# Kernel optimization log

Hardware: AMD Instinct MI355X
Metric: run time of the kernel (lower is better)

## Reference

```python
"""One inference step (DEPTH layers) of a hybrid decoder trunk: parallel sliding-window GQA with sinks + Hawk RG-LRU branches merged by per-channel sigmoid gates, followed by a squared-ReLU MLP and a per-layer input embedding.

Inputs:
  x_prompt    (BATCH, SEQ, D_MODEL)             new prompt sequences, positions 0..SEQ-1
  x_sample    (DEC_BATCH, DEC_SEQ, D_MODEL)     new tokens at positions PAST_LEN..PAST_LEN+DEC_SEQ-1
  cache_k_win (DEPTH, DEC_BATCH, WINDOW, KV_HEADS, HEAD_DIM)  last WINDOW post-QK-norm keys, oldest first
  cache_v_win (DEPTH, DEC_BATCH, WINDOW, KV_HEADS, HEAD_DIM)  last WINDOW values, oldest first
  state_conv  (DEPTH, DEC_BATCH, CONV_W-1, D_RNN)  last CONV_W-1 RG-LRU conv input rows
  state_h     (DEPTH, DEC_BATCH, D_RNN)          RG-LRU hidden state after position PAST_LEN-1
  p_prompt    (DEPTH, BATCH, SEQ, PLE_DIM), p_sample (DEPTH, DEC_BATCH, DEC_SEQ, PLE_DIM)
  weights (per-layer weights stacked on a leading DEPTH axis; rel_bias shared by all layers)

Output tuple:
  (y_prompt (BATCH, SEQ, D_MODEL),
   y_sample (DEC_BATCH, DEC_SEQ, D_MODEL),
   k_win_prompt (DEPTH, BATCH, WINDOW, KV_HEADS, HEAD_DIM),
   v_win_prompt (DEPTH, BATCH, WINDOW, KV_HEADS, HEAD_DIM),
   conv_prompt  (DEPTH, BATCH, CONV_W-1, D_RNN),
   h_prompt     (DEPTH, BATCH, D_RNN),
   k_win_sample (DEPTH, DEC_BATCH, WINDOW, KV_HEADS, HEAD_DIM),
   v_win_sample (DEPTH, DEC_BATCH, WINDOW, KV_HEADS, HEAD_DIM),
   conv_sample  (DEPTH, DEC_BATCH, CONV_W-1, D_RNN),
   h_sample     (DEPTH, DEC_BATCH, D_RNN))
"""
import math
import jax, jax.numpy as jnp
from jax import lax
import numpy as np

D_MODEL = 1024
BATCH = 8
SEQ = 2048
DEPTH = 1
DEC_BATCH = 128
DEC_SEQ = 4

N_HEADS = 8
KV_HEADS = 2
GROUP = N_HEADS // KV_HEADS
HEAD_DIM = 64
Q_W = N_HEADS * HEAD_DIM
KV_W = KV_HEADS * HEAD_DIM
WINDOW = 128
REL_BUCKETS = 32
REL_MAX_DIST = 128
D_RNN = D_MODEL
RNN_BLOCKS = 16
RNN_BS = D_RNN // RNN_BLOCKS
CONV_W = 4
RG_C = 8.0
D_FF = 4 * D_MODEL
PLE_DIM = 256
EPS = 1e-6
NEG_INF = -1e30
IN_SIZES = (Q_W, KV_W, KV_W, D_RNN, D_RNN, D_MODEL, D_MODEL)
IN_COLS = sum(IN_SIZES)
IN_SPLITS = [int(s) for s in np.cumsum(IN_SIZES)[:-1]]


def rmsnorm(x, g):
    xf = x.astype(jnp.float32)
    y = xf * lax.rsqrt(jnp.mean(xf * xf, axis=-1, keepdims=True) + EPS) * g.astype(jnp.float32)
    return y.astype(x.dtype)


def rel_bucket(dist):
    n = jnp.maximum(dist, 0)
    max_exact = REL_BUCKETS // 2
    nf = jnp.maximum(n, 1).astype(jnp.float32)
    large = max_exact + (jnp.log(nf / max_exact) / math.log(REL_MAX_DIST / max_exact)
                         * (REL_BUCKETS - max_exact)).astype(jnp.int32)
    large = jnp.minimum(large, REL_BUCKETS - 1)
    return jnp.where(n < max_exact, n, large)


def window_attend(q, k, v, key_valid, sinks, rel_bias):
    B, N, Tq, H, Dh = q.shape
    Tk = k.shape[2]
    qg = q.reshape(B, N, Tq, KV_HEADS, GROUP, Dh)
    logits = jnp.einsum('bnqkgd,bnskd->bnkgqs', qg, k).astype(jnp.float32) * (Dh ** -0.5)
    dist = jnp.arange(Tq)[:, None] + (Tk - Tq) - jnp.arange(Tk)[None, :]
    bias = rel_bias[rel_bucket(dist)].astype(jnp.float32)
    bias = jnp.transpose(bias, (2, 0, 1)).reshape(KV_HEADS, GROUP, Tq, Tk)
    mask = (dist >= 0) & (dist <= WINDOW)
    mask = mask & key_valid[:, None, None, None, :]
    logits = jnp.where(mask, logits + bias, NEG_INF)
    sink = sinks.astype(jnp.float32).reshape(KV_HEADS, GROUP, 1, 1)
    m = jnp.maximum(jnp.max(logits, axis=-1, keepdims=True), sink)
    e = jnp.exp(logits - m)
    probs = e / (jnp.sum(e, axis=-1, keepdims=True) + jnp.exp(sink - m))
    out = jnp.einsum('bnkgqs,bnskd->bnqkgd', probs.astype(v.dtype), v)
    return out.reshape(B, N, Tq, H * Dh)


def causal_conv(x, prev, w, b):
    T = x.shape[1]
    xp = jnp.concatenate([prev.astype(x.dtype), x], axis=1)
    y = b + sum(w[j] * xp[:, j:j + T] for j in range(CONV_W))
    return y, xp[:, -(CONV_W - 1):]


def rglru(x, h0, wa, ba, wx, bx, lam):
    B, T, _ = x.shape
    xb = x.reshape(B, T, RNN_BLOCKS, RNN_BS)
    r = jax.nn.sigmoid((jnp.einsum('btnd,nde->btne', xb, wa).reshape(B, T, D_RNN) + ba).astype(jnp.float32))
    i = jax.nn.sigmoid((jnp.einsum('btnd,nde->btne', xb, wx).reshape(B, T, D_RNN) + bx).astype(jnp.float32))
    log_a = -RG_C * jax.nn.softplus(-lam.astype(jnp.float32)) * r
    a = jnp.exp(log_a)
    bterm = jnp.sqrt(-jnp.expm1(2.0 * log_a)) * (i * x.astype(jnp.float32))
    bterm = bterm.at[:, 0].add(a[:, 0] * h0.astype(jnp.float32))

    def combine(c1, c2):
        a1, b1 = c1
        a2, b2 = c2
        return a1 * a2, a2 * b1 + b2

    _, h = lax.associative_scan(combine, (a, bterm), axis=1)
    return h, h[:, -1]


def layer(x, p, k_past, v_past, conv_prev, h0, rel_bias, lw):
    B, T, _ = x.shape
    xn = rmsnorm(x, lw['norm1_g'])
    proj = xn @ lw['w_in']
    q, k, v, xr, gr, ga_logit, gr_logit = jnp.split(proj, IN_SPLITS, axis=-1)
    q = rmsnorm(q.reshape(B, T, N_HEADS, HEAD_DIM), lw['q_norm_g'])
    k = rmsnorm(k.reshape(B, T, KV_HEADS, HEAD_DIM), lw['k_norm_g'])
    v = v.reshape(B, T, KV_HEADS, HEAD_DIM)
    if k_past is None:
        nb = T // WINDOW
        qb = q.reshape(B, nb, WINDOW, N_HEADS, HEAD_DIM)
        kb = k.reshape(B, nb, WINDOW, KV_HEADS, HEAD_DIM)
        vb = v.reshape(B, nb, WINDOW, KV_HEADS, HEAD_DIM)
        kk = jnp.concatenate([jnp.concatenate([jnp.zeros_like(kb[:, :1]), kb[:, :-1]], axis=1), kb], axis=2)
        vv = jnp.concatenate([jnp.concatenate([jnp.zeros_like(vb[:, :1]), vb[:, :-1]], axis=1), vb], axis=2)
        key_valid = (jnp.arange(nb)[:, None] > 0) | (jnp.arange(2 * WINDOW)[None, :] >= WINDOW)
        att = window_attend(qb, kk, vv, key_valid, lw['sinks'], rel_bias).reshape(B, T, Q_W)
        k_all, v_all = k, v
        conv_prev = jnp.zeros((B, CONV_W - 1, D_RNN), x.dtype)
        h0 = jnp.zeros((B, D_RNN), jnp.float32)
    else:
        k_all = jnp.concatenate([k_past.astype(k.dtype), k], axis=1)
        v_all = jnp.concatenate([v_past.astype(v.dtype), v], axis=1)
        key_valid = jnp.ones((1, k_all.shape[1]), bool)
        att = window_attend(q[:, None], k_all[:, None], v_all[:, None], key_valid,
                            lw['sinks'], rel_bias)[:, 0]
    new_k = k_all[:, -WINDOW:]
    new_v = v_all[:, -WINDOW:]
    xc, new_conv = causal_conv(xr, conv_prev, lw['conv_w'], lw['conv_b'])
    h, h_last = rglru(xc, h0, lw['rg_wa'], lw['rg_ba'], lw['rg_wx'], lw['rg_bx'], lw['rg_lambda'])
    rnn = (h.astype(x.dtype) * jax.nn.gelu(gr)) @ lw['w_o_rnn']
    mix = (jax.nn.sigmoid(ga_logit) * (att @ lw['w_o_attn']) + jax.nn.sigmoid(gr_logit) * rnn) @ lw['w_out']
    x = x + mix
    hmid = jax.nn.relu(rmsnorm(x, lw['norm2_g']) @ lw['w_up'])
    x = x + (hmid * hmid) @ lw['w_down']
    gate = jax.nn.sigmoid(rmsnorm(x, lw['ple_norm_g']) @ lw['w_ple_gate'])
    x = x + gate * (p.astype(x.dtype) @ lw['w_ple'])
    return x, new_k, new_v, new_conv, h_last


def setup_inputs(seed: int = 0) -> dict:
    key = jax.random.key(seed)
    ks = jax.random.split(key, 32)
    f32 = jnp.float32

    def nrm(k, shape, scale=1.0):
        return jax.random.normal(k, shape, f32) * scale

    def gain(k, n):
        return 1.0 + 0.02 * jax.random.normal(k, (DEPTH, n), f32)

    u = jax.random.uniform(ks[20], (DEPTH, D_RNN), f32, minval=0.9, maxval=0.999)
    a0 = u ** (1.0 / RG_C)
    return {
        'x_prompt': nrm(ks[0], (BATCH, SEQ, D_MODEL)),
        'x_sample': nrm(ks[1], (DEC_BATCH, DEC_SEQ, D_MODEL)),
        'cache_k_win': nrm(ks[2], (DEPTH, DEC_BATCH, WINDOW, KV_HEADS, HEAD_DIM)),
        'cache_v_win': nrm(ks[3], (DEPTH, DEC_BATCH, WINDOW, KV_HEADS, HEAD_DIM)),
        'state_conv': nrm(ks[4], (DEPTH, DEC_BATCH, CONV_W - 1, D_RNN)),
        'state_h': nrm(ks[5], (DEPTH, DEC_BATCH, D_RNN), 0.5),
        'p_prompt': nrm(ks[6], (DEPTH, BATCH, SEQ, PLE_DIM)),
        'p_sample': nrm(ks[7], (DEPTH, DEC_BATCH, DEC_SEQ, PLE_DIM)),
        'rel_bias': nrm(ks[8], (REL_BUCKETS, N_HEADS), 0.2),
        'norm1_g': gain(ks[9], D_MODEL),
        'w_in': nrm(ks[10], (DEPTH, D_MODEL, IN_COLS), D_MODEL ** -0.5),
        'q_norm_g': gain(ks[11], HEAD_DIM),
        'k_norm_g': gain(ks[12], HEAD_DIM),
        'sinks': nrm(ks[13], (DEPTH, N_HEADS), 0.5),
        'w_o_attn': nrm(ks[14], (DEPTH, Q_W, D_MODEL), Q_W ** -0.5),
        'conv_w': nrm(ks[15], (DEPTH, CONV_W, D_RNN), CONV_W ** -0.5),
        'conv_b': nrm(ks[16], (DEPTH, D_RNN), 0.02),
        'rg_wa': nrm(ks[17], (DEPTH, RNN_BLOCKS, RNN_BS, RNN_BS), RNN_BS ** -0.5),
        'rg_ba': nrm(ks[18], (DEPTH, D_RNN), 0.02),
        'rg_wx': nrm(ks[19], (DEPTH, RNN_BLOCKS, RNN_BS, RNN_BS), RNN_BS ** -0.5),
        'rg_bx': nrm(ks[21], (DEPTH, D_RNN), 0.02),
        'rg_lambda': jnp.log(a0) - jnp.log1p(-a0),
        'w_o_rnn': nrm(ks[22], (DEPTH, D_RNN, D_MODEL), D_RNN ** -0.5),
        'w_out': nrm(ks[23], (DEPTH, D_MODEL, D_MODEL), D_MODEL ** -0.5),
        'norm2_g': gain(ks[24], D_MODEL),
        'w_up': nrm(ks[25], (DEPTH, D_MODEL, D_FF), D_MODEL ** -0.5),
        'w_down': nrm(ks[26], (DEPTH, D_FF, D_MODEL), D_FF ** -0.5),
        'ple_norm_g': gain(ks[27], D_MODEL),
        'w_ple_gate': nrm(ks[28], (DEPTH, D_MODEL, D_MODEL), D_MODEL ** -0.5),
        'w_ple': nrm(ks[29], (DEPTH, PLE_DIM, D_MODEL), PLE_DIM ** -0.5),
    }


def reference(x_prompt, x_sample, cache_k_win, cache_v_win, state_conv, state_h, p_prompt, p_sample,
              rel_bias, norm1_g, w_in, q_norm_g, k_norm_g, sinks, w_o_attn, conv_w, conv_b,
              rg_wa, rg_ba, rg_wx, rg_bx, rg_lambda, w_o_rnn, w_out, norm2_g, w_up, w_down,
              ple_norm_g, w_ple_gate, w_ple):
    xp, xs = x_prompt, x_sample
    kp_l, vp_l, cp_l, hp_l, ksl, vsl, csl, hsl = [], [], [], [], [], [], [], []
    for i in range(DEPTH):
        lw = dict(norm1_g=norm1_g[i], w_in=w_in[i], q_norm_g=q_norm_g[i], k_norm_g=k_norm_g[i],
                  sinks=sinks[i], w_o_attn=w_o_attn[i], conv_w=conv_w[i], conv_b=conv_b[i],
                  rg_wa=rg_wa[i], rg_ba=rg_ba[i], rg_wx=rg_wx[i], rg_bx=rg_bx[i],
                  rg_lambda=rg_lambda[i], w_o_rnn=w_o_rnn[i], w_out=w_out[i], norm2_g=norm2_g[i],
                  w_up=w_up[i], w_down=w_down[i], ple_norm_g=ple_norm_g[i],
                  w_ple_gate=w_ple_gate[i], w_ple=w_ple[i])
        xp, kp, vp, cp, hp = layer(xp, p_prompt[i], None, None, None, None, rel_bias, lw)
        xs, kss, vss, css, hss = layer(xs, p_sample[i], cache_k_win[i], cache_v_win[i],
                                       state_conv[i], state_h[i], rel_bias, lw)
        kp_l.append(kp); vp_l.append(vp); cp_l.append(cp); hp_l.append(hp)
        ksl.append(kss); vsl.append(vss); csl.append(css); hsl.append(hss)
    return (xp, xs,
            jnp.stack(kp_l), jnp.stack(vp_l), jnp.stack(cp_l), jnp.stack(hp_l),
            jnp.stack(ksl), jnp.stack(vsl), jnp.stack(csl), jnp.stack(hsl))
```

## Files before the change

kernel.hip:

```cpp
#include <hip/hip_runtime.h>
#include <cstdio>
#include <cstdint>

#ifndef MK_LAUNCHES
#define MK_LAUNCHES 1
#endif

#define LAS __attribute__((address_space(3)))
typedef unsigned short bf16;
typedef short bf16x8 __attribute__((ext_vector_type(8)));
typedef short s16x4 __attribute__((ext_vector_type(4)));
typedef float f32x4 __attribute__((ext_vector_type(4)));
typedef unsigned u32x4 __attribute__((ext_vector_type(4)));
typedef unsigned u32x2 __attribute__((ext_vector_type(2)));
typedef __bf16 bf16v2 __attribute__((ext_vector_type(2)));

constexpr int D = 1024, SEQ = 2048, NBAT = 8, MP = NBAT * SEQ, DB = 128, DS = 4, MS = DB * DS, M = MP + MS;
constexpr int QW = 512, KVW = 128, NIN = 4864, DFF = 4096, PLE = 256;
constexpr float EPS = 1e-6f;
constexpr size_t O_Y = 0, O_KP = (size_t)M * D, O_VP = O_KP + 8 * 128 * 128, O_CP = O_VP + 8 * 128 * 128, O_HP = O_CP + 8 * 3 * 1024,
                 O_KS = O_HP + 8 * 1024, O_VS = O_KS + (size_t)128 * 128 * 128, O_CS = O_VS + (size_t)128 * 128 * 128, O_HS = O_CS + 128 * 3 * 1024;
constexpr size_t MiB = 1u << 20;
constexpr size_t WS_CTL = 0, WS_FLAGS = 49152, WS_GBAR = 65536, CTL_ZERO_BYTES = 65536 + 8 * 13824;
constexpr size_t WS_WIN = 1 * MiB, WS_WOA = 11 * MiB, WS_WOR = 12 * MiB, WS_WOUT = 14 * MiB, WS_WUP = 16 * MiB, WS_WDN = 24 * MiB, WS_WPG = 32 * MiB,
                 WS_WPLE = 34 * MiB, WS_WRGA = 34 * MiB + 512 * 1024, WS_WRGX = 34 * MiB + 640 * 1024, WS_SS2 = 35 * MiB, WS_SS3 = 37 * MiB  , WS_AGG = 39 * MiB;
constexpr size_t WS_ACT = 40 * MiB, DOM_STRIDE = 108 * MiB;
constexpr size_t WS_QA = 40 * MiB, WS_K = 57 * MiB, WS_V = 62 * MiB;
constexpr size_t WS_X1B = 40 * MiB;
constexpr size_t WS_XR = 73 * MiB, WS_G2 = 73 * MiB, WS_PE = 73 * MiB;
constexpr size_t WS_PB = 106 * MiB;
constexpr size_t WS_XN = 124 * MiB, WS_MIX = 124 * MiB, WS_HMID = 124 * MiB;
constexpr size_t WS_GR = 157 * MiB, WS_SGA = 190 * MiB, WS_SGR = 223 * MiB, WS_END = 256 * MiB;
constexpr int LDS_BYTES = 147456, MISC_OFF = 131072 + 320;

__device__ __forceinline__ unsigned pk2(float lo, float hi) { bf16v2 v; v.x = (__bf16)lo; v.y = (__bf16)hi; return __builtin_bit_cast(unsigned, v); }
__device__ __forceinline__ float bflo(unsigned w) { return __builtin_bit_cast(float, w << 16); }
__device__ __forceinline__ float bfhi(unsigned w) { return __builtin_bit_cast(float, w & 0xffff0000u); }
__device__ __forceinline__ float fexp(float x) { return __builtin_amdgcn_exp2f(x * 1.44269504089f); }
__device__ __forceinline__ float fsigmoid(float x) { return __builtin_amdgcn_rcpf(1.0f + fexp(-x)); }
__device__ __forceinline__ f32x4 fsigmoid4(f32x4 x) { return (f32x4){fsigmoid(x[0]), fsigmoid(x[1]), fsigmoid(x[2]), fsigmoid(x[3])}; }
__device__ __forceinline__ float fgelu(float x) { const float u = x * x; return x * fsigmoid(x * (1.5957691216f + 0.0713548163f * u)); }
__device__ __forceinline__ float wave_sum(float v) {
#pragma unroll
    for (int o = 1; o < 64; o <<= 1) v += __shfl_xor(v, o);
    return v;
}
#define NT_LD(p) __builtin_nontemporal_load(p)
#define NT_ST(v, p) __builtin_nontemporal_store((v), (p))
__device__ __forceinline__ int lane_fresh() { int l; asm volatile("v_mbcnt_lo_u32_b32 %0, -1, 0\n\tv_mbcnt_hi_u32_b32 %0, -1, %0" : "=v"(l)); return l; }
#define LDS_WAIT() asm volatile("s_waitcnt lgkmcnt(0)" ::: "memory")
#define VM_WAIT() asm volatile("s_waitcnt vmcnt(0)" ::: "memory")
#define MFMA16(a, b, c) __builtin_amdgcn_mfma_f32_16x16x32_bf16((a), (b), (c), 0, 0, 0)

#define XB_TMO      128
#define XB_XCNT(j)  (256  + 64 * (j))
#define XB_XSUB(j)  (1280 + 64 * (j))
#define XB_XGEN(j)  (2304 + 64 * (j))
#define XB_TOP      3328
#define XB_TOPGEN   3392
#define XCD_BAR_WORDS 3456
#define XB_SPIN_CAP (1u << 18)
__device__ __forceinline__ unsigned xb_ld(unsigned* p)              { return __hip_atomic_load(p, __ATOMIC_RELAXED, __HIP_MEMORY_SCOPE_AGENT); }
__device__ __forceinline__ unsigned xb_add(unsigned* p, unsigned v) { return __hip_atomic_fetch_add(p, v, __ATOMIC_RELAXED, __HIP_MEMORY_SCOPE_AGENT); }
__device__ __forceinline__ unsigned xb_xcc_id() { return (unsigned)__builtin_amdgcn_s_getreg((3 << 11) | 20) & 0xFu; }
#define XB_SPIN(cond, bar) do { unsigned _sp = 0; while (cond) { __builtin_amdgcn_s_sleep(1); \
    if ((++_sp & 255u) == 0u) { if (xb_ld(&(bar)[XB_TMO])) break; if (_sp > XB_SPIN_CAP) { atomicAdd(&(bar)[XB_TMO], 1u); break; } } } } while (0)
__device__ __forceinline__ void xcd_barrier_post(unsigned* bar, int wid) { if (wid == 0 && lane_fresh() == 0) (void)xb_add(&bar[XB_XCNT(xb_xcc_id())], 1u); }
__device__ __forceinline__ void xcd_barrier_complete(unsigned* bar, unsigned x, unsigned& nloc, unsigned& nx, unsigned G) {
    unsigned sum, cnt, mine, sp = 0u;
    for (;;) {
        sum = 0u; cnt = 0u; mine = 0u;
#pragma unroll
        for (unsigned j = 0; j < 16; ++j) { const unsigned c = xb_ld(&bar[XB_XCNT(j)]); sum += c; cnt += (c > 0u) ? 1u : 0u; mine = (j == x) ? c : mine; }
        if (sum == G) break;
        __builtin_amdgcn_s_sleep(1);
        if ((++sp & 255u) == 0u) { if (xb_ld(&bar[XB_TMO])) break; if (sp > XB_SPIN_CAP) { atomicAdd(&bar[XB_TMO], 1u); break; } }
    }
    nloc = mine > 0u ? mine : 1u; nx = cnt > 0u ? cnt : 1u;
}
__device__ __forceinline__ void xcd_barrier(unsigned* bar, volatile LAS unsigned* st, unsigned ng, int wid, bool inner = false) {
    asm volatile("s_waitcnt vmcnt(0)" ::: "memory");
    __syncthreads();
    if (wid == 0 && lane_fresh() == 0) {
        const unsigned x = xb_xcc_id();
        __builtin_amdgcn_s_waitcnt(0);
        unsigned nloc = st[0], nx = st[1];
        if (nloc == 0u) { xcd_barrier_complete(bar, x, nloc, nx, ng); st[0] = nloc; st[1] = nx; }
        const unsigned k = st[2]; st[2] = k + 1u;
        const unsigned old = xb_add(&bar[XB_XSUB(x)], 1u);
        const unsigned gen = old / nloc;
        if (old + 1u == (gen + 1u) * nloc) {
            if (inner && nx == 1u) asm volatile("buffer_inv sc1\n\ts_waitcnt vmcnt(0)" ::: "memory");
            else asm volatile("buffer_wbl2 sc1\n\tbuffer_inv sc1\n\ts_waitcnt vmcnt(0)" ::: "memory");
            const unsigned og = xb_add(&bar[XB_TOP], 1u);
            const unsigned tg = og / nx;
            if (og + 1u == (tg + 1u) * nx) { xb_add(&bar[XB_TOPGEN], 1u); asm volatile("s_waitcnt vmcnt(0)" ::: "memory"); }
            else XB_SPIN(xb_ld(&bar[XB_TOPGEN]) == k, bar);
        } else {
            __builtin_amdgcn_fence(__ATOMIC_ACQUIRE, "agent");
            asm volatile("s_waitcnt vmcnt(0)" ::: "memory");
            XB_SPIN(xb_ld(&bar[XB_TOPGEN]) == k, bar);
        }
    }
    __syncthreads();
}

struct Args { const float* in[30]; float* out; unsigned char* ws; int ph_lo, ph_hi; };
template <int I> __device__ __forceinline__ const float* karg() {
    const float* p;
    asm volatile("s_load_dwordx2 %0, %1, %2\n\ts_waitcnt lgkmcnt(0)" : "=s"(p) : "s"(__builtin_amdgcn_kernarg_segment_ptr()), "n"(I * 8) : "memory");
    return p;
}
enum In { I_XP = 0, I_XS = 1, I_CK = 2, I_CV = 3, I_SCONV = 4, I_SH = 5, I_PP = 6, I_PS = 7, I_RELB = 8, I_N1G = 9, I_WIN = 10, I_QG = 11, I_KG = 12, I_SINKS = 13, I_WOA = 14, I_CONVW = 15, I_CONVB = 16,
          I_RGWA = 17, I_RGBA = 18, I_RGWX = 19, I_RGBX = 20, I_RGLAM = 21, I_WOR = 22, I_WOUT = 23, I_N2G = 24, I_WUP = 25, I_WDN = 26, I_PNG = 27, I_WPG = 28, I_WPLE = 29, I_OUT = 30, I_WS = 31 };
struct Ctx { float* out; unsigned char* ws; unsigned char* wd; const float* p0; const float* p1; int G, c, dom; };
#define WSP(T, off) ((T*)(C.ws + (off)))
constexpr size_t GRP_STRIDE = DOM_STRIDE / 4;
__device__ __forceinline__ int row_grp(int l) { return l < 8192 ? (l >> 11) : ((l - 8192) >> 6); }
__device__ __forceinline__ int row_loc(int l) { return l < 8192 ? (l & 2047) : 2048 + ((l - 8192) & 63); }
#define WSG(T, off, lrow) ((T*)(C.wd + (size_t)row_grp(lrow) * GRP_STRIDE + ((off) - WS_ACT) / 8))
#define LR(m) ((m) < MP ? (m) - 8192 * C.dom : (m) - (MP + 256 * C.dom - 8192))

constexpr int BM = 256, BK = 64, HALF = 128, HTB = HALF * BK * 2, NXCD = 8, WGM = 8;
__device__ __forceinline__ int lds_byte(int r, int c) { const int st = (r >> 4) * 2 + (c >> 5), rr = r & 15, cc = c & 31, ob = rr * 64 + cc * 2; return st * 1024 + (ob ^ (((ob >> 9) & 1) << 5)); }
__device__ __forceinline__ void stage_rc(int b, int& R, int& C) { const int st = b / 1024, sb = b % 1024, swz = sb ^ (((sb >> 9) & 1) << 5); R = (st >> 1) * 16 + swz / 64; C = (st & 1) * 32 + (swz % 64) / 2; }
__device__ __forceinline__ int perm32(int rho) { const int n = rho >> 4, i = rho & 15; return 8 * (i >> 2) + 4 * n + (i & 3); }

enum Kind { K_IN = 0, K_ATT = 1, K_RNN = 2, K_OUT = 3, K_PE = 4, K_UP = 5, K_DOWN = 6, K_PLE = 7, K_ATTS = 8, K_RNNS = 9 };
enum Phase { PH_IN = 1, PH_P2 = 2, PH_MIX = 3, PH_OUT = 4, PH_UP = 5, PH_DOWN = 6, PH_PLE = 7 };
struct Unit { const char* A; const char* B; int K; int kind; int row0; int lrow0; int col0; };

__device__ __forceinline__ void tile_order(int L, int nM, int nN, int& pm, int& pn) {
    constexpr int NX = 4;
    const int nwg = nM * nN; int wgid = L;
    { const int q = nwg / NX, r = nwg % NX, xcd = wgid % NX, off = wgid / NX; wgid = (xcd < r ? xcd * (q + 1) : r * (q + 1) + (xcd - r) * q) + off; }
    const int nig = WGM * nN, gid = wgid / nig, fm = gid * WGM, gsz = (nM - fm) < WGM ? (nM - fm) : WGM;
    pm = fm + ((wgid % nig) % gsz); pn = (wgid % nig) / gsz;
}
template <int PH> struct Sched {
    int G, c, dom; const char* ws; const char* wd;
    __device__ __forceinline__ bool next(int i, Unit& u) const {
        int pmd, pn;
        if constexpr (PH == PH_IN) {
            if (G == 128) {
                const int k = c & 3, j = c >> 2;
                const bool donor = (k == 1 && j >= 26 && j <= 28) || (k == 2 && j == 24), recv = (k == 1 && j >= 29) || (k == 2 && j == 29);
                if (i > 4) return false;
                int off = 32 * i + j;
                if (donor) { if (i == 4) return false; if (i == 3) off = 128 + j; }
                else if (recv) { if (i == 4) off = 96 + (k == 1 ? j - 3 : 24); }
                else if (off >= (k < 3 ? 157 : 156)) return false;
                if (off < 152) { pmd = 8 * k + (off & 7); pn = off >> 3; } else { pmd = 32; pn = 5 * k + (off - 152); }
            } else { const int L = i * G + c; if (L >= 33 * 19) return false; tile_order(L, 33, 19, pmd, pn); } }
        else if constexpr (PH == PH_MIX) { const int L = (i >> 1) * G + c; if (L >= 128) return false; tile_order(L, 32, 4, pmd, pn); }
        else if constexpr (PH == PH_OUT) { const int n1 = c < 128 ? (128 - c + G - 1) / G : 0; const int L = (i < n1 ? i : i - n1) * G + c; if (i >= n1 && L >= 128) return false; tile_order(L, 32, 4, pmd, pn); }
        else if constexpr (PH == PH_UP) { const int L = i * G + c; if (L >= 32 * 16) return false; tile_order(L, 32, 16, pmd, pn); }
        else { const int L = i * G + c; if (L >= 128) return false; tile_order(L, 32, 4, pmd, pn); }
        const int pm = pmd < 32 ? dom * 32 + pmd : 64 + dom;
        if constexpr (PH == PH_IN) { u.A = pmd < 32 ? wd + (size_t)(pmd >> 3) * GRP_STRIDE + (WS_XN - WS_ACT) / 8 + (size_t)(pmd & 7) * 256 * 1024 * 2 : wd + (WS_XN - WS_ACT) / 8 + (size_t)2048 * 1024 * 2;     u.B = ws + WS_WIN + (size_t)pn * 256 * 1024 * 2; u.K = 1024; u.kind = K_IN; }
        else if constexpr (PH == PH_MIX) {
            if ((i & 1) == 0) { u.A = wd + (size_t)(pmd >> 3) * GRP_STRIDE + (WS_QA - WS_ACT) / 8 + (size_t)(pmd & 7) * 256 * 512 * 2; u.B = ws + WS_WOA + (size_t)pn * 256 * 512 * 2; u.K = 512; u.kind = K_ATT; }
            else { u.A = wd + (size_t)(pmd >> 3) * GRP_STRIDE + (WS_GR - WS_ACT) / 8 + (size_t)(pmd & 7) * 256 * 1024 * 2; u.B = ws + WS_WOR + (size_t)pn * 256 * 1024 * 2; u.K = 1024; u.kind = K_RNN; } }
        else if constexpr (PH == PH_OUT) { const int n1 = c < 128 ? (128 - c + G - 1) / G : 0;
            if (i < n1) { u.A = wd + (size_t)(pmd >> 3) * GRP_STRIDE + (WS_MIX - WS_ACT) / 8 + (size_t)(pmd & 7) * 256 * 1024 * 2; u.B = ws + WS_WOUT + (size_t)pn * 256 * 1024 * 2; u.K = 1024; u.kind = K_OUT; }
            else { u.A = wd + (size_t)(pmd >> 3) * GRP_STRIDE + (WS_PB - WS_ACT) / 8 + (size_t)(pmd & 7) * 256 * 256 * 2; u.B = ws + WS_WPLE + (size_t)pn * 256 * 256 * 2; u.K = 256; u.kind = K_PE; } }
        else if constexpr (PH == PH_UP) { u.A = wd + (size_t)(pmd >> 3) * GRP_STRIDE + (WS_X1B - WS_ACT) / 8 + (size_t)(pmd & 7) * 256 * 1024 * 2; u.B = ws + WS_WUP + (size_t)pn * 256 * 1024 * 2; u.K = 1024; u.kind = K_UP; }
        else if constexpr (PH == PH_DOWN) { u.A = wd + (size_t)(pmd >> 3) * GRP_STRIDE + (WS_HMID - WS_ACT) / 8 + (size_t)(pmd & 7) * 256 * 4096 * 2; u.B = ws + WS_WDN + (size_t)pn * 256 * 4096 * 2; u.K = 4096; u.kind = K_DOWN; }
        else { u.A = wd + (size_t)(pmd >> 3) * GRP_STRIDE + (WS_X1B - WS_ACT) / 8 + (size_t)(pmd & 7) * 256 * 1024 * 2; u.B = ws + WS_WPG + (size_t)pn * 256 * 1024 * 2; u.K = 1024; u.kind = K_PLE; }
        u.row0 = pm * 256; u.lrow0 = pmd * 256; u.col0 = pn * 256; return true;
    }
};

__device__ __forceinline__ void st_bf16x8(bf16* p, const f32x4& a, const f32x4& b) { u32x4 w; w.x = pk2(a[0], a[1]); w.y = pk2(a[2], a[3]); w.z = pk2(b[0], b[1]); w.w = pk2(b[2], b[3]); *(u32x4*)p = w; }
__device__ __forceinline__ void st_bf16x8_wt(const Ctx& C, bf16* p, const f32x4& a, const f32x4& b) { u32x4 w; w.x = pk2(a[0], a[1]); w.y = pk2(a[2], a[3]); w.z = pk2(b[0], b[1]); w.w = pk2(b[2], b[3]);
    __builtin_amdgcn_raw_buffer_store_b128(w, __builtin_amdgcn_make_buffer_rsrc(C.wd, (short)0, 0x7fffffff, 0x00020000), (unsigned)((unsigned char*)p - C.wd), 0, 16); }
__device__ __forceinline__ void ld_bf16x8(const bf16* p, f32x4& a, f32x4& b) { const u32x4 w = *(const u32x4*)p; a = (f32x4){bflo(w.x), bfhi(w.x), bflo(w.y), bfhi(w.y)}; b = (f32x4){bflo(w.z), bfhi(w.z), bflo(w.w), bfhi(w.w)}; }
__device__ __forceinline__ float row_ss(const f32x4 (&v)[2][2]) {
    float s = 0.f;
#pragma unroll
    for (int bj = 0; bj < 2; ++bj)
#pragma unroll
        for (int n = 0; n < 2; ++n) s += (v[bj][n][0] * v[bj][n][0] + v[bj][n][1] * v[bj][n][1]) + (v[bj][n][2] * v[bj][n][2] + v[bj][n][3] * v[bj][n][3]);
    s += __shfl_xor(s, 16); s += __shfl_xor(s, 32); return s;
}
__device__ __forceinline__ float rstd_of(float ss) { return __builtin_amdgcn_rsqf(ss * (1.0f / 1024.0f) + EPS); }
template <int KIND>
__device__ __forceinline__ void epi_row(const Ctx& C, int rowu, int fr, int c64, int fq, f32x4 (&v)[2][2]) {
    const int lru = LR(rowu);
    const unsigned l512 = (unsigned)(fr * QW + 8 * fq), l128 = (unsigned)(fr * KVW + 8 * fq), l1k = (unsigned)(fr * D + 8 * fq), l4k = (unsigned)(fr * DFF + 8 * fq);
#define ST_IN(p_, a_, b_) do { if (rowu >= MP) st_bf16x8_wt(C, p_, a_, b_); else st_bf16x8(p_, a_, b_); } while (0)
    if constexpr (KIND == K_IN) {
        if (c64 < 768) {
            if (c64 < 640) {
                const float sc = __builtin_amdgcn_rsqf(row_ss(v) * (1.0f / 64.0f) + EPS) * (c64 < 512 ? 0.125f : 1.0f);
                const float* g = (c64 < 512 ? C.p0 : C.p1) + (unsigned)(8 * fq);
#pragma unroll
                for (int bj = 0; bj < 2; ++bj) { const f32x4 g0 = *(const f32x4*)(g + 32 * bj), g1 = *(const f32x4*)(g + 32 * bj + 4); v[bj][0] = v[bj][0] * g0 * sc; v[bj][1] = v[bj][1] * g1 * sc; }
            }
            if (c64 < 512) {
                bf16* ub = WSG(bf16, WS_QA, lru) + (size_t)row_loc(lru) * QW + c64;
#pragma unroll
                for (int bj = 0; bj < 2; ++bj) ST_IN(ub + l512 + 32 * bj, v[bj][0], v[bj][1]);
            } else {
                const bool isk = c64 < 640; const int ccu = c64 - (isk ? 512 : 640);
                bf16* ub = WSG(bf16, isk ? WS_K : WS_V, lru) + (size_t)row_loc(lru) * KVW + ccu;
#pragma unroll
                for (int bj = 0; bj < 2; ++bj) ST_IN(ub + l128 + 32 * bj, v[bj][0], v[bj][1]);
                if (rowu < MP) { const int b = rowu >> 11, tu = rowu & 2047;
                    if (tu >= SEQ - 128) { float* w = C.out + (isk ? O_KP : O_VP) + ((size_t)(b * 128 + tu - (SEQ - 128)) * 128 + ccu) + l128;
#pragma unroll
                        for (int bj = 0; bj < 2; ++bj) { *(f32x4*)(w + 32 * bj) = v[bj][0]; *(f32x4*)(w + 32 * bj + 4) = v[bj][1]; } } }
                else { const int bu = (rowu - MP) >> 2;
                    float* w = C.out + (isk ? O_KS : O_VS) + ((size_t)(bu * 128 + 124) * 128 + ccu) + (unsigned)((fr >> 2) * 16384 + (fr & 3) * 128 + 8 * fq);
#pragma unroll
                    for (int bj = 0; bj < 2; ++bj) { *(f32x4*)(w + 32 * bj) = v[bj][0]; *(f32x4*)(w + 32 * bj + 4) = v[bj][1]; } }
            }
        } else if (c64 < 1792) {
            const int ccu = c64 - 768;
            bf16* ub = WSG(bf16, WS_XR, lru) + (size_t)row_loc(lru) * D + ccu;
#pragma unroll
            for (int bj = 0; bj < 2; ++bj) ST_IN(ub + l1k + 32 * bj, v[bj][0], v[bj][1]);
            if (rowu < MP) { const int b = rowu >> 11, tu = rowu & 2047;
                if (tu == SEQ - 16 && fr >= 13) { float* w = C.out + O_CP + ((size_t)(b * 3 - 13) * D + ccu) + l1k;
#pragma unroll
                    for (int bj = 0; bj < 2; ++bj) { *(f32x4*)(w + 32 * bj) = v[bj][0]; *(f32x4*)(w + 32 * bj + 4) = v[bj][1]; } } }
            else { const int bu = (rowu - MP) >> 2;
                if ((fr & 3) >= 1) { float* w = C.out + O_CS + ((size_t)(bu * 3 - 1) * D + ccu) + (unsigned)((fr >> 2) * 3 * D + (fr & 3) * D + 8 * fq);
#pragma unroll
                    for (int bj = 0; bj < 2; ++bj) { *(f32x4*)(w + 32 * bj) = v[bj][0]; *(f32x4*)(w + 32 * bj + 4) = v[bj][1]; } } }
        } else {
            const bool isg = c64 < 2816; size_t off; int ccu;
            if (isg) { off = WS_GR; ccu = c64 - 1792; } else if (c64 < 3840) { off = WS_SGA; ccu = c64 - 2816; } else { off = WS_SGR; ccu = c64 - 3840; }
            bf16* ub = WSG(bf16, off, lru) + (size_t)row_loc(lru) * D + ccu;
#pragma unroll
            for (int bj = 0; bj < 2; ++bj) {
#pragma unroll
                for (int n = 0; n < 2; ++n)
#pragma unroll
                    for (int j = 0; j < 4; ++j) v[bj][n][j] = isg ? fgelu(v[bj][n][j]) : v[bj][n][j];
                ST_IN(ub + l1k + 32 * bj, v[bj][0], v[bj][1]); }
        }
#undef ST_IN
    } else if constexpr (KIND == K_ATT) {
        const bf16* ua = WSG(const bf16, WS_SGA, lru) + (size_t)row_loc(lru) * D + c64; bf16* ug = WSG(bf16, WS_G2, lru) + (size_t)row_loc(lru) * D + c64;
#pragma unroll
        for (int bj = 0; bj < 2; ++bj) { f32x4 a0, a1; ld_bf16x8(ua + l1k + 32 * bj, a0, a1); st_bf16x8(ug + l1k + 32 * bj, v[bj][0] * fsigmoid4(a0), v[bj][1] * fsigmoid4(a1)); }
    } else if constexpr (KIND == K_RNN) {
        const bf16* ur = WSG(const bf16, WS_SGR, lru) + (size_t)row_loc(lru) * D + c64; const bf16* ug = WSG(const bf16, WS_G2, lru) + (size_t)row_loc(lru) * D + c64; bf16* um = WSG(bf16, WS_MIX, lru) + (size_t)row_loc(lru) * D + c64;
#pragma unroll
        for (int bj = 0; bj < 2; ++bj) { f32x4 r0, r1, g0, g1; ld_bf16x8(ur + l1k + 32 * bj, r0, r1); ld_bf16x8(ug + l1k + 32 * bj, g0, g1); st_bf16x8(um + l1k + 32 * bj, g0 + v[bj][0] * fsigmoid4(r0), g1 + v[bj][1] * fsigmoid4(r1)); }
    } else if constexpr (KIND == K_ATTS) {
        const bf16* ua = WSG(const bf16, WS_SGA, lru) + (size_t)row_loc(lru) * D + c64; const bf16* ur = WSG(const bf16, WS_SGR, lru) + (size_t)row_loc(lru) * D + c64;
#pragma unroll
        for (int bj = 0; bj < 2; ++bj) { f32x4 a0, a1, r0, r1; ld_bf16x8(ua + l1k + 32 * bj, a0, a1); ld_bf16x8(ur + l1k + 32 * bj, r0, r1);
#pragma unroll
            for (int j = 0; j < 4; ++j) { v[bj][0][j] *= (1.f + fexp(-r0[j])) * __builtin_amdgcn_rcpf(1.f + fexp(-a0[j])); v[bj][1][j] *= (1.f + fexp(-r1[j])) * __builtin_amdgcn_rcpf(1.f + fexp(-a1[j])); } }
    } else if constexpr (KIND == K_RNNS) {
        const bf16* ur = WSG(const bf16, WS_SGR, lru) + (size_t)row_loc(lru) * D + c64; bf16* um = WSG(bf16, WS_MIX, lru) + (size_t)row_loc(lru) * D + c64;
#pragma unroll
        for (int bj = 0; bj < 2; ++bj) { f32x4 r0, r1; ld_bf16x8(ur + l1k + 32 * bj, r0, r1); st_bf16x8(um + l1k + 32 * bj, v[bj][0] * fsigmoid4(r0), v[bj][1] * fsigmoid4(r1)); }
    } else if constexpr (KIND == K_OUT || KIND == K_DOWN) {
        bf16* ub = WSG(bf16, WS_X1B, lru) + (size_t)row_loc(lru) * D + c64;
        if constexpr (KIND == K_OUT) {
            const float* src = (rowu < MP ? C.p0 + (size_t)rowu * D : C.p1 + (size_t)(rowu - MP) * D) + c64 + l1k;
#pragma unroll
            for (int bj = 0; bj < 2; ++bj) { v[bj][0] += *(const f32x4*)(src + 32 * bj); v[bj][1] += *(const f32x4*)(src + 32 * bj + 4); }
        } else {
#pragma unroll
            for (int bj = 0; bj < 2; ++bj) { f32x4 x0, x1; ld_bf16x8(ub + l1k + 32 * bj, x0, x1); v[bj][0] += x0; v[bj][1] += x1; }
        }
#pragma unroll
        for (int bj = 0; bj < 2; ++bj) st_bf16x8(ub + l1k + 32 * bj, v[bj][0], v[bj][1]);
        const float ss = row_ss(v);
        if (fq == 0) unsafeAtomicAdd(WSP(float, (KIND == K_OUT) ? WS_SS2 : WS_SS3) + rowu + fr, ss);
    } else if constexpr (KIND == K_PE) {
        bf16* ub = WSG(bf16, WS_PE, lru) + (size_t)row_loc(lru) * D + c64;
#pragma unroll
        for (int bj = 0; bj < 2; ++bj) st_bf16x8(ub + l1k + 32 * bj, v[bj][0], v[bj][1]);
    } else if constexpr (KIND == K_UP) {
        const float rs = rstd_of((WSP(const float, WS_SS2) + rowu)[fr]);
        bf16* ub = WSG(bf16, WS_HMID, lru) + (size_t)row_loc(lru) * DFF + c64;
#pragma unroll
        for (int bj = 0; bj < 2; ++bj) {
#pragma unroll
            for (int n = 0; n < 2; ++n)
#pragma unroll
                for (int j = 0; j < 4; ++j) { const float h = fmaxf(v[bj][n][j] * rs, 0.f); v[bj][n][j] = h * h; }
            st_bf16x8(ub + l4k + 32 * bj, v[bj][0], v[bj][1]); }
    } else {
        const float rs = rstd_of((WSP(const float, WS_SS3) + rowu)[fr]);
        float* dst = C.out + (size_t)rowu * D + c64 + l1k;
        const bf16* up = WSG(const bf16, WS_PE, lru) + (size_t)row_loc(lru) * D + c64; const bf16* ux = WSG(const bf16, WS_X1B, lru) + (size_t)row_loc(lru) * D + c64;
#pragma unroll
        for (int bj = 0; bj < 2; ++bj) { f32x4 p0, p1, y0, y1; ld_bf16x8(up + l1k + 32 * bj, p0, p1); ld_bf16x8(ux + l1k + 32 * bj, y0, y1);
#pragma unroll
            for (int j = 0; j < 4; ++j) { y0[j] += fsigmoid(v[bj][0][j] * rs) * p0[j]; y1[j] += fsigmoid(v[bj][1][j] * rs) * p1[j]; }
            *(f32x4*)(dst + 32 * bj) = y0; *(f32x4*)(dst + 32 * bj + 4) = y1; }
    }
}
template <int KIND>
__device__ __forceinline__ void epi_unit(const Ctx& C, f32x4 (&acc)[2][2][4][2], const Unit& u, int wr, int wc, int fr, int fq) {
    constexpr bool SW = (KIND != K_IN);
    const int c64 = u.col0 + 64 * wc + (SW ? 32 * wr : 0), sgn = (SW && wr) ? -32 : 32;
    const unsigned l1k = (unsigned)(fr * D + 8 * fq), l4k = (unsigned)(fr * DFF + 8 * fq);
#define ROWU(r) (u.row0 + ((r) >> 2) * HALF + wr * 64 + ((r) & 3) * 16)
#define LROWU(r) (u.lrow0 + ((r) >> 2) * HALF + wr * 64 + ((r) & 3) * 16)
#define ACC(r, bj, n) acc[(r) >> 2][bj][(r) & 3][n]
#define ZERO(r) do { ACC(r, 0, 0) = (f32x4){0.f, 0.f, 0.f, 0.f}; ACC(r, 0, 1) = (f32x4){0.f, 0.f, 0.f, 0.f}; ACC(r, 1, 0) = (f32x4){0.f, 0.f, 0.f, 0.f}; ACC(r, 1, 1) = (f32x4){0.f, 0.f, 0.f, 0.f}; } while (0)
    if constexpr (KIND == K_IN) {
#pragma unroll
        for (int r = 0; r < 8; ++r) { f32x4 v[2][2] = {{ACC(r, 0, 0), ACC(r, 0, 1)}, {ACC(r, 1, 0), ACC(r, 1, 1)}}; epi_row<KIND>(C, ROWU(r), fr, c64, fq, v); ZERO(r); }
    } else if constexpr (KIND == K_PE) {
#pragma unroll
        for (int r = 0; r < 8; ++r) {
#pragma unroll
            for (int bj = 0; bj < 2; ++bj) st_bf16x8(WSG(bf16, WS_PE, LROWU(r)) + (size_t)row_loc(LROWU(r)) * D + c64 + l1k + bj * sgn, ACC(r, bj, 0), ACC(r, bj, 1));
            ZERO(r); }
    } else if constexpr (KIND == K_ATT) {
        u32x4 a[8][2];
#pragma unroll
        for (int r = 0; r < 8; ++r)
#pragma unroll
            for (int bj = 0; bj < 2; ++bj) a[r][bj] = *(const u32x4*)(WSG(const bf16, WS_SGA, LROWU(r)) + (size_t)row_loc(LROWU(r)) * D + c64 + l1k + bj * sgn);
#pragma unroll
        for (int r = 0; r < 8; ++r) {
#pragma unroll
            for (int bj = 0; bj < 2; ++bj) { const u32x4 w = a[r][bj];
                st_bf16x8(WSG(bf16, WS_G2, LROWU(r)) + (size_t)row_loc(LROWU(r)) * D + c64 + l1k + bj * sgn, ACC(r, bj, 0) * fsigmoid4((f32x4){bflo(w.x), bfhi(w.x), bflo(w.y), bfhi(w.y)}), ACC(r, bj, 1) * fsigmoid4((f32x4){bflo(w.z), bfhi(w.z), bflo(w.w), bfhi(w.w)})); }
            ZERO(r); }
    } else if constexpr (KIND == K_RNN) {
#pragma unroll
        for (int b4 = 0; b4 < 8; b4 += 4) {
            u32x4 g[4][2], s[4][2];
#pragma unroll
            for (int q = 0; q < 4; ++q)
#pragma unroll
                for (int bj = 0; bj < 2; ++bj) { g[q][bj] = *(const u32x4*)(WSG(const bf16, WS_G2, LROWU(b4 + q)) + (size_t)row_loc(LROWU(b4 + q)) * D + c64 + l1k + bj * sgn); s[q][bj] = *(const u32x4*)(WSG(const bf16, WS_SGR, LROWU(b4 + q)) + (size_t)row_loc(LROWU(b4 + q)) * D + c64 + l1k + bj * sgn); }
#pragma unroll
            for (int q = 0; q < 4; ++q) { const int r = b4 + q;
#pragma unroll
                for (int bj = 0; bj < 2; ++bj) { const u32x4 gw = g[q][bj], sw = s[q][bj];
                    st_bf16x8(WSG(bf16, WS_MIX, LROWU(r)) + (size_t)row_loc(LROWU(r)) * D + c64 + l1k + bj * sgn,
                              (f32x4){bflo(gw.x), bfhi(gw.x), bflo(gw.y), bfhi(gw.y)} + ACC(r, bj, 0) * fsigmoid4((f32x4){bflo(sw.x), bfhi(sw.x), bflo(sw.y), bfhi(sw.y)}),
                              (f32x4){bflo(gw.z), bfhi(gw.z), bflo(gw.w), bfhi(gw.w)} + ACC(r, bj, 1) * fsigmoid4((f32x4){bflo(sw.z), bfhi(sw.z), bflo(sw.w), bfhi(sw.w)})); }
                ZERO(r); }
            asm volatile("" ::: "memory");
        }
    } else if constexpr (KIND == K_OUT) {
#pragma unroll
        for (int b4 = 0; b4 < 8; b4 += 4) {
            f32x4 x[4][2][2];
#pragma unroll
            for (int q = 0; q < 4; ++q) { const int rowu = ROWU(b4 + q); const float* src = (rowu < MP ? C.p0 + (size_t)rowu * D : C.p1 + (size_t)(rowu - MP) * D) + c64 + l1k;
#pragma unroll
                for (int bj = 0; bj < 2; ++bj) { x[q][bj][0] = NT_LD((const f32x4*)(src + bj * sgn)); x[q][bj][1] = NT_LD((const f32x4*)(src + bj * sgn + 4)); } }
#pragma unroll
            for (int q = 0; q < 4; ++q) { const int r = b4 + q; f32x4 v[2][2];
#pragma unroll
                for (int bj = 0; bj < 2; ++bj) { v[bj][0] = ACC(r, bj, 0) + x[q][bj][0]; v[bj][1] = ACC(r, bj, 1) + x[q][bj][1]; st_bf16x8(WSG(bf16, WS_X1B, LROWU(r)) + (size_t)row_loc(LROWU(r)) * D + c64 + l1k + bj * sgn, v[bj][0], v[bj][1]); }
                const float ss = row_ss(v);
                if (fq == 0) unsafeAtomicAdd(WSP(float, WS_SS2) + ROWU(r) + fr, ss);
                ZERO(r); }
            asm volatile("" ::: "memory");
        }
    } else if constexpr (KIND == K_UP) {
        float rs[8];
#pragma unroll
        for (int r = 0; r < 8; ++r) rs[r] = (WSP(const float, WS_SS2) + ROWU(r))[fr];
#pragma unroll
        for (int r = 0; r < 8; ++r) { const float k = rstd_of(rs[r]);
#pragma unroll
            for (int bj = 0; bj < 2; ++bj) { f32x4 h0 = ACC(r, bj, 0) * k, h1 = ACC(r, bj, 1) * k;
#pragma unroll
                for (int j = 0; j < 4; ++j) { const float a = fmaxf(h0[j], 0.f), b = fmaxf(h1[j], 0.f); h0[j] = a * a; h1[j] = b * b; }
                st_bf16x8(WSG(bf16, WS_HMID, LROWU(r)) + (size_t)row_loc(LROWU(r)) * DFF + c64 + l4k + bj * sgn, h0, h1); }
            ZERO(r); }
    } else if constexpr (KIND == K_DOWN) {
        u32x4 x[8][2];
#pragma unroll
        for (int r = 0; r < 8; ++r)
#pragma unroll
            for (int bj = 0; bj < 2; ++bj) x[r][bj] = *(const u32x4*)(WSG(const bf16, WS_X1B, LROWU(r)) + (size_t)row_loc(LROWU(r)) * D + c64 + l1k + bj * sgn);
#pragma unroll
        for (int r = 0; r < 8; ++r) { f32x4 v[2][2];
#pragma unroll
            for (int bj = 0; bj < 2; ++bj) { const u32x4 w = x[r][bj]; v[bj][0] = ACC(r, bj, 0) + (f32x4){bflo(w.x), bfhi(w.x), bflo(w.y), bfhi(w.y)}; v[bj][1] = ACC(r, bj, 1) + (f32x4){bflo(w.z), bfhi(w.z), bflo(w.w), bfhi(w.w)};
                st_bf16x8(WSG(bf16, WS_X1B, LROWU(r)) + (size_t)row_loc(LROWU(r)) * D + c64 + l1k + bj * sgn, v[bj][0], v[bj][1]); }
            const float ss = row_ss(v);
            if (fq == 0) unsafeAtomicAdd(WSP(float, WS_SS3) + ROWU(r) + fr, ss);
            ZERO(r); }
    } else {
#pragma unroll
        for (int b4 = 0; b4 < 8; b4 += 4) {
            u32x4 p[4][2], x[4][2]; float rs[4];
#pragma unroll
            for (int q = 0; q < 4; ++q) { rs[q] = (WSP(const float, WS_SS3) + ROWU(b4 + q))[fr];
#pragma unroll
                for (int bj = 0; bj < 2; ++bj) { p[q][bj] = NT_LD((const u32x4*)(WSG(const bf16, WS_PE, LROWU(b4 + q)) + (size_t)row_loc(LROWU(b4 + q)) * D + c64 + l1k + bj * sgn)); x[q][bj] = *(const u32x4*)(WSG(const bf16, WS_X1B, LROWU(b4 + q)) + (size_t)row_loc(LROWU(b4 + q)) * D + c64 + l1k + bj * sgn); } }
#pragma unroll
            for (int q = 0; q < 4; ++q) { const int r = b4 + q; const float k = rstd_of(rs[q]); float* dst = C.out + (size_t)ROWU(r) * D + c64 + l1k;
#pragma unroll
                for (int bj = 0; bj < 2; ++bj) { const u32x4 pw = p[q][bj], xw = x[q][bj];
                    f32x4 y0 = (f32x4){bflo(xw.x), bfhi(xw.x), bflo(xw.y), bfhi(xw.y)}, y1 = (f32x4){bflo(xw.z), bfhi(xw.z), bflo(xw.w), bfhi(xw.w)};
                    const f32x4 p0 = (f32x4){bflo(pw.x), bfhi(pw.x), bflo(pw.y), bfhi(pw.y)}, p1 = (f32x4){bflo(pw.z), bfhi(pw.z), bflo(pw.w), bfhi(pw.w)};
#pragma unroll
                    for (int j = 0; j < 4; ++j) { y0[j] += fsigmoid(ACC(r, bj, 0)[j] * k) * p0[j]; y1[j] += fsigmoid(ACC(r, bj, 1)[j] * k) * p1[j]; }
                    NT_ST(y0, (f32x4*)(dst + bj * sgn)); NT_ST(y1, (f32x4*)(dst + bj * sgn + 4)); }
                ZERO(r); }
            asm volatile("" ::: "memory");
        }
    }
#undef ROWU
#undef LROWU
#undef ACC
#undef ZERO
}

struct XLoad { u32x4 a, b; f32x4 x0, x1; float rs; };
template <int KIND>
__device__ __forceinline__ void epi_extra_load(const Ctx& C, XLoad& xl, const Unit& u, int wr, int wc, int fr, int fq) {
    const int pmd = u.lrow0 >> 8, lsu = 8192 + 8 * pmd, gsu = MP + 256 * C.dom + 8 * pmd, cx = u.col0 + 64 * wc + 32 * wr;
    const unsigned l1k = (unsigned)(fr * D + 8 * fq);
    xl.a = (u32x4){0u, 0u, 0u, 0u}; xl.b = (u32x4){0u, 0u, 0u, 0u}; xl.x0 = (f32x4){0.f, 0.f, 0.f, 0.f}; xl.x1 = (f32x4){0.f, 0.f, 0.f, 0.f}; xl.rs = 0.f;
    if (fr < 8) {
        if constexpr (KIND == K_ATT) { xl.a = *(const u32x4*)(WSG(const bf16, WS_SGA, lsu) + (size_t)row_loc(lsu) * D + cx + l1k); xl.b = *(const u32x4*)(WSG(const bf16, WS_SGR, lsu) + (size_t)row_loc(lsu) * D + cx + l1k); }
        else if constexpr (KIND == K_RNN) { xl.b = *(const u32x4*)(WSG(const bf16, WS_SGR, lsu) + (size_t)row_loc(lsu) * D + cx + l1k); }
        else if constexpr (KIND == K_OUT) { const float* s = C.p1 + (size_t)(gsu - MP) * D + cx + l1k; xl.x0 = NT_LD((const f32x4*)s); xl.x1 = NT_LD((const f32x4*)(s + 4)); }
        else if constexpr (KIND == K_UP) { xl.rs = (WSP(const float, WS_SS2) + gsu)[fr]; }
        else if constexpr (KIND == K_DOWN) { xl.a = *(const u32x4*)(WSG(const bf16, WS_X1B, lsu) + (size_t)row_loc(lsu) * D + cx + l1k); }
        else if constexpr (KIND == K_PLE) { xl.rs = (WSP(const float, WS_SS3) + gsu)[fr]; xl.a = *(const u32x4*)(WSG(const bf16, WS_X1B, lsu) + (size_t)row_loc(lsu) * D + cx + l1k); xl.b = NT_LD((const u32x4*)(WSG(const bf16, WS_PE, lsu) + (size_t)row_loc(lsu) * D + cx + l1k)); }
    }
}
#define UNPK_LO(q_) ((f32x4){bflo((q_).x), bfhi((q_).x), bflo((q_).y), bfhi((q_).y)})
#define UNPK_HI(q_) ((f32x4){bflo((q_).z), bfhi((q_).z), bflo((q_).w), bfhi((q_).w)})
template <int KIND>
__device__ __forceinline__ void epi_extra(const Ctx& C, f32x4 (&ax)[2], const XLoad& xl, const Unit& u, int wr, int wc, int fr, int fq) {
    const int pmd = u.lrow0 >> 8, lsu = 8192 + 8 * pmd, gsu = MP + 256 * C.dom + 8 * pmd, cx = u.col0 + 64 * wc + 32 * wr;
    const unsigned l1k = (unsigned)(fr * D + 8 * fq), l4k = (unsigned)(fr * DFF + 8 * fq);
    const bool ok = fr < 8;
    if constexpr (KIND == K_ATT) {
        const f32x4 a0 = UNPK_LO(xl.a), a1 = UNPK_HI(xl.a), r0 = UNPK_LO(xl.b), r1 = UNPK_HI(xl.b);
#pragma unroll
        for (int j = 0; j < 4; ++j) { ax[0][j] *= (1.f + fexp(-r0[j])) * __builtin_amdgcn_rcpf(1.f + fexp(-a0[j])); ax[1][j] *= (1.f + fexp(-r1[j])) * __builtin_amdgcn_rcpf(1.f + fexp(-a1[j])); }
        return;
    } else if constexpr (KIND == K_RNN) {
        if (ok) st_bf16x8(WSG(bf16, WS_MIX, lsu) + (size_t)row_loc(lsu) * D + cx + l1k, ax[0] * fsigmoid4(UNPK_LO(xl.b)), ax[1] * fsigmoid4(UNPK_HI(xl.b)));
    } else if constexpr (KIND == K_OUT || KIND == K_DOWN) {
        f32x4 v0, v1;
        if constexpr (KIND == K_OUT) { v0 = ax[0] + xl.x0; v1 = ax[1] + xl.x1; } else { v0 = ax[0] + UNPK_LO(xl.a); v1 = ax[1] + UNPK_HI(xl.a); }
        if (ok) st_bf16x8(WSG(bf16, WS_X1B, lsu) + (size_t)row_loc(lsu) * D + cx + l1k, v0, v1);
        float ss = (v0[0] * v0[0] + v0[1] * v0[1]) + (v0[2] * v0[2] + v0[3] * v0[3]) + (v1[0] * v1[0] + v1[1] * v1[1]) + (v1[2] * v1[2] + v1[3] * v1[3]);
        ss += __shfl_xor(ss, 16); ss += __shfl_xor(ss, 32);
        if (ok && fq == 0) unsafeAtomicAdd(WSP(float, (KIND == K_OUT) ? WS_SS2 : WS_SS3) + gsu + fr, ss);
    } else if constexpr (KIND == K_PE) {
        if (ok) st_bf16x8(WSG(bf16, WS_PE, lsu) + (size_t)row_loc(lsu) * D + cx + l1k, ax[0], ax[1]);
    } else if constexpr (KIND == K_UP) {
        const float k = rstd_of(xl.rs); f32x4 h0 = ax[0] * k, h1 = ax[1] * k;
#pragma unroll
        for (int j = 0; j < 4; ++j) { const float a = fmaxf(h0[j], 0.f), b = fmaxf(h1[j], 0.f); h0[j] = a * a; h1[j] = b * b; }
        if (ok) st_bf16x8(WSG(bf16, WS_HMID, lsu) + (size_t)row_loc(lsu) * DFF + cx + l4k, h0, h1);
    } else {
        const float k = rstd_of(xl.rs); f32x4 y0 = UNPK_LO(xl.a), y1 = UNPK_HI(xl.a); const f32x4 p0 = UNPK_LO(xl.b), p1 = UNPK_HI(xl.b);
#pragma unroll
        for (int j = 0; j < 4; ++j) { y0[j] += fsigmoid(ax[0][j] * k) * p0[j]; y1[j] += fsigmoid(ax[1][j] * k) * p1[j]; }
        if (ok) { float* dst = C.out + (size_t)gsu * D + cx + l1k; NT_ST(y0, (f32x4*)dst); NT_ST(y1, (f32x4*)(dst + 4)); }
    }
    ax[0] = (f32x4){0.f, 0.f, 0.f, 0.f}; ax[1] = (f32x4){0.f, 0.f, 0.f, 0.f};
}
#undef UNPK_LO
#undef UNPK_HI

template <int PH>
__device__ __forceinline__ int gemm_phase(LAS unsigned char* lds, const Ctx& C, int wid) {
    const int lane = lane_fresh(), tid = wid * 64 + lane, wr = wid >> 2, wc = wid & 3, fr = lane & 15, fq = lane >> 4;
    Sched<PH> S; S.G = C.G; S.c = C.c; S.dom = C.dom; S.ws = (const char*)C.ws; S.wd = (const char*)C.wd;
#define STAGE_IDS() int sRa[2], sRb[2], sC[2], xRC; { const int sl = lane_fresh(), stid = wid * 64 + sl; \
        _Pragma("unroll") for (int i = 0; i < 2; ++i) { int R, Cc; stage_rc(stid * 16 + i * 8192, R, Cc); sRa[i] = R; sRb[i] = 64 * (R >> 5) + perm32(R & 31); sC[i] = Cc; } \
        const int L = wid * 256 + sl * 4, st = L >> 10, sb = L & 1023, ob = sb ^ (((sb >> 9) & 1) << 5); xRC = (((ob >> 6) & 7) << 8) | (st * 32 + (ob & 63) / 2); }
    const size_t kstep = (size_t)(BK * 2);
    const unsigned ldsw = (unsigned)wid * 1024u;
    const int aoff = lds_byte(wr * 64 + fr, fq * 8), boff = lds_byte(wc * 32 + fr, fq * 8), xoffr = lds_byte(fr, fq * 8);
    constexpr bool XT = (PH != PH_IN);
    constexpr int XA_OFF = 131072 + 4096;
    const int boff0 = boff + (XT ? wr * HTB : 0), boff1 = boff + (XT ? (wr ^ 1) * HTB : HTB);
    const unsigned xldsw = (unsigned)wid * 256u;
#define PG8_XSTAGE(b, gbase, v) do { if constexpr (XT) __builtin_amdgcn_global_load_lds((const unsigned*)((const char*)(gbase) + (v)), (LAS unsigned*)(lds + XA_OFF + (b) * 2048 + xldsw), 4, 0, 0); } while (0)
#define PG8_LDX(b) do { if constexpr (XT) { Xt[0] = *(const LAS bf16x8*)(lds + XA_OFF + (b) * 2048 + xoffr); Xt[1] = *(const LAS bf16x8*)(lds + XA_OFF + (b) * 2048 + xoffr + 1024); } } while (0)
#define PG8_XMMA() do { if constexpr (XT) { __builtin_amdgcn_s_setprio(1); \
        _Pragma("unroll") for (int n = 0; n < 2; ++n) _Pragma("unroll") for (int k = 0; k < 2; ++k) accx[n] = __builtin_amdgcn_mfma_f32_16x16x32_bf16(B0[n][k], Xt[k], accx[n], 0, 0, 0); \
        __builtin_amdgcn_s_setprio(0); } } while (0)
#define XVOFF(u) ((unsigned)((xRC >> 8) * (u).K + (xRC & 255)) * 2u + (unsigned)((2048 - 248 * (((u).lrow0 >> 8) & 7)) * (u).K * 2))
#define PG8_SA(b, h) (((b) * 2 + (h)) * HTB)
#define PG8_SB(b, h) ((4 + (b) * 2 + (h)) * HTB)
#define PG8_STAGE(bufoff, gbase, v0, d1) do {   \
        __builtin_amdgcn_global_load_lds((const unsigned*)((const char*)(gbase) + (v0)), (LAS unsigned*)(lds + (bufoff) + ldsw), 16, 0, 0); \
        __builtin_amdgcn_global_load_lds((const unsigned*)((const char*)(gbase) + (d1) + (v0)), (LAS unsigned*)(lds + (bufoff) + ldsw + 8192), 16, 0, 0); } while (0)
#define PG8_LDA(dst, b, h) do { _Pragma("unroll") for (int m = 0; m < 4; ++m) _Pragma("unroll") for (int k = 0; k < 2; ++k) dst[m][k] = *(const LAS bf16x8*)(lds + PG8_SA(b, h) + aoff + m * 2048 + k * 1024); } while (0)
#define PG8_LDB(dst, b, h) do { _Pragma("unroll") for (int n = 0; n < 2; ++n) _Pragma("unroll") for (int k = 0; k < 2; ++k) dst[n][k] = *(const LAS bf16x8*)(lds + PG8_SB(b, 0) + ((h) ? boff1 : boff0) + n * 2048 + k * 1024); } while (0)
#define PG8_MMA(ai, bj, At, Bt) do { __builtin_amdgcn_s_setprio(1); _Pragma("unroll") for (int m = 0; m < 4; ++m) _Pragma("unroll") for (int n = 0; n < 2; ++n) _Pragma("unroll") for (int k = 0; k < 2; ++k) \
        acc[ai][bj][m][n] = __builtin_amdgcn_mfma_f32_16x16x32_bf16(Bt[n][k], At[m][k], acc[ai][bj][m][n], 0, 0, 0); __builtin_amdgcn_s_setprio(0); } while (0)
#define PG8_WAIT_V(n) asm volatile("s_waitcnt vmcnt(" #n ")" ::: "memory")
#define PG8_WAIT_LOOP() do { if constexpr (XT) PG8_WAIT_V(9); else PG8_WAIT_V(8); } while (0)
#define PG8_WAIT_L(n) asm volatile("s_waitcnt lgkmcnt(" #n ")" ::: "memory")
#define PG8_BAR __builtin_amdgcn_s_barrier()
#define PG8_SCHED __builtin_amdgcn_sched_barrier(0)
    Unit cur, nxt; int ui = 0, nsamp = 0;
    if (!S.next(0, cur)) return 0;
    f32x4 acc[2][2][4][2];
#pragma unroll
    for (int a = 0; a < 2; ++a)
#pragma unroll
        for (int b = 0; b < 2; ++b)
#pragma unroll
            for (int m = 0; m < 4; ++m)
#pragma unroll
                for (int n = 0; n < 2; ++n) acc[a][b][m][n] = (f32x4){0.f, 0.f, 0.f, 0.f};
    bf16x8 At[4][2], B0[2][2], B1[2][2], Xt[2];
    f32x4 accx[2] = {(f32x4){0.f, 0.f, 0.f, 0.f}, (f32x4){0.f, 0.f, 0.f, 0.f}};
    const char* cA = cur.A; const char* cB = cur.B; unsigned vX, vA0, vB0;
    { STAGE_IDS(); vX = XVOFF(cur); vA0 = (unsigned)(sRa[0] * cur.K + sC[0]) * 2u; vB0 = (unsigned)(sRb[0] * cur.K + sC[0]) * 2u; }
    unsigned hA = (PH == PH_IN && cur.lrow0 == 8192) ? (unsigned)(2 * GRP_STRIDE) : (unsigned)(HALF * cur.K * 2), hB = (unsigned)(32 * cur.K * 2);
    PG8_XSTAGE(0, cA, vX);
    PG8_STAGE(PG8_SB(0, 0), cB, vB0, hB * 4u); PG8_STAGE(PG8_SB(0, 1), cB + hB, vB0, hB * 4u); PG8_STAGE(PG8_SA(0, 0), cA, vA0, hA >> 1); PG8_STAGE(PG8_SA(0, 1), cA + hA, vA0, hA >> 1);
    if (wr == 1) PG8_BAR;
    PG8_WAIT_V(2); PG8_BAR;
    PG8_STAGE(PG8_SB(1, 0), cB + kstep, vB0, hB * 4u); PG8_STAGE(PG8_SA(1, 0), cA + kstep, vA0, hA >> 1); PG8_STAGE(PG8_SB(1, 1), cB + hB + kstep, vB0, hB * 4u);
    PG8_WAIT_V(6); PG8_BAR;
    for (;;) {
        const bool has_next = S.next(ui + 1, nxt);
        const char* nA = has_next ? nxt.A : cA; const char* nB = has_next ? nxt.B : cB; const int nK = has_next ? nxt.K : cur.K;
        unsigned nvX, nvA0, nvB0;
        { STAGE_IDS(); nvX = has_next ? XVOFF(nxt) : vX; nvA0 = (unsigned)(sRa[0] * nK + sC[0]) * 2u; nvB0 = (unsigned)(sRb[0] * nK + sC[0]) * 2u; }
        const unsigned nhA = (PH == PH_IN && has_next && nxt.lrow0 == 8192) ? (unsigned)(2 * GRP_STRIDE) : (unsigned)(HALF * nK * 2), nhB = (unsigned)(32 * nK * 2);
        const int nt = cur.K / BK;
        for (int t = 0; t < nt; t += 2) {
            const bool last = (t == nt - 2);
            const char* a1 = cA + (size_t)(t + 1) * kstep;
            const char* a2 = last ? nA : cA + (size_t)(t + 2) * kstep; const char* b2 = last ? nB : cB + (size_t)(t + 2) * kstep;
            const char* a3 = a2 + kstep; const char* b3 = b2 + kstep;
            const unsigned xA0 = last ? nvA0 : vA0, xB0 = last ? nvB0 : vB0;
            const unsigned xhA = last ? nhA : hA, xhB = last ? nhB : hB;
            const unsigned xvX = last ? nvX : vX;
            PG8_LDB(B0, 0, 0); PG8_LDB(B1, 0, 1); PG8_SCHED; PG8_LDA(At, 0, 0); PG8_STAGE(PG8_SA(1, 1), a1 + hA, vA0, hA >> 1); PG8_XSTAGE(1, a1, vX);
            PG8_WAIT_LOOP(); PG8_WAIT_L(0); PG8_BAR; PG8_MMA(0, 0, At, B0); PG8_MMA(0, 1, At, B1); PG8_BAR; PG8_SCHED;
            PG8_LDA(At, 0, 1); PG8_LDX(0); PG8_STAGE(PG8_SB(0, 0), b2, xB0, xhB * 4u); PG8_STAGE(PG8_SB(0, 1), b2 + xhB, xB0, xhB * 4u); PG8_STAGE(PG8_SA(0, 0), a2, xA0, xhA >> 1);
            PG8_WAIT_LOOP(); PG8_WAIT_L(0); PG8_BAR; PG8_MMA(1, 0, At, B0); PG8_MMA(1, 1, At, B1); PG8_XMMA(); PG8_BAR; PG8_SCHED;
            PG8_LDB(B0, 1, 0); PG8_LDB(B1, 1, 1); PG8_SCHED; PG8_LDA(At, 1, 0); PG8_STAGE(PG8_SA(0, 1), a2 + xhA, xA0, xhA >> 1); PG8_XSTAGE(0, a2, xvX);
            PG8_WAIT_LOOP(); PG8_WAIT_L(0); PG8_BAR; PG8_MMA(0, 0, At, B0); PG8_MMA(0, 1, At, B1); PG8_BAR; PG8_SCHED;
            PG8_LDA(At, 1, 1); PG8_LDX(1); PG8_STAGE(PG8_SB(1, 0), b3, xB0, xhB * 4u); PG8_STAGE(PG8_SB(1, 1), b3 + xhB, xB0, xhB * 4u); PG8_STAGE(PG8_SA(1, 0), a3, xA0, xhA >> 1);
            PG8_WAIT_LOOP(); PG8_WAIT_L(0); PG8_BAR; PG8_MMA(1, 0, At, B0); PG8_MMA(1, 1, At, B1); PG8_XMMA(); PG8_BAR; PG8_SCHED;
        }
        if (wr == 0) PG8_BAR;
        const int el = lane_fresh(), efr = el & 15, efq = el >> 4;
#define EPI(KIND) do { XLoad xl; epi_extra_load<KIND>(C, xl, cur, wr, wc, efr, efq); epi_unit<KIND>(C, acc, cur, wr, wc, efr, efq); epi_extra<KIND>(C, accx, xl, cur, wr, wc, efr, efq); } while (0)
        if constexpr (PH == PH_IN) epi_unit<K_IN>(C, acc, cur, wr, wc, efr, efq);
        else if constexpr (PH == PH_MIX) { if (cur.kind == K_ATT) EPI(K_ATT); else EPI(K_RNN); }
        else if constexpr (PH == PH_OUT) { if (cur.kind == K_OUT) EPI(K_OUT); else EPI(K_PE); }
        else if constexpr (PH == PH_UP) EPI(K_UP);
        else if constexpr (PH == PH_DOWN) EPI(K_DOWN);
        else EPI(K_PLE);
#undef EPI
        if constexpr (PH == PH_IN) nsamp += (cur.lrow0 == 8192) ? 1 : 0;
        if (!has_next) break;
        cur = nxt; cA = nA; cB = nB; vX = nvX; ++ui; vA0 = nvA0; vB0 = nvB0; hA = nhA; hB = nhB;
        if (wr == 1) PG8_BAR;
    }
    PG8_WAIT_V(0);
    PG8_BAR;
    return nsamp;
#undef STAGE_IDS
#undef PG8_XSTAGE
#undef PG8_LDX
#undef PG8_XMMA
#undef XVOFF
#undef PG8_WAIT_LOOP
#undef PG8_SA
#undef PG8_SB
#undef PG8_STAGE
#undef PG8_LDA
#undef PG8_LDB
#undef PG8_MMA
#undef PG8_WAIT_V
#undef PG8_WAIT_L
#undef PG8_BAR
#undef PG8_SCHED
}

__device__ __forceinline__ void p0_transpose_item(const float* W, int K, int N, bf16* WT, const float* gain, LAS float* scr, int item, int lane) {
    const int nblk = N / 32, kb = item / nblk, nb = item % nblk, k0 = 64 * kb, n0 = 32 * nb;
    const int kl = lane >> 3, n4 = (lane & 7) * 4;
    f32x4 w[8]; float g[8];
#pragma unroll
    for (int i = 0; i < 8; ++i) { w[i] = NT_LD((const f32x4*)(W + (size_t)(k0 + kl + 8 * i) * N + n0 + n4)); g[i] = gain ? gain[k0 + kl + 8 * i] : 1.f; }
#pragma unroll
    for (int i = 0; i < 8; ++i) { LAS float* s = scr + (kl + 8 * i) * 33 + n4; s[0] = w[i][0] * g[i]; s[1] = w[i][1] * g[i]; s[2] = w[i][2] * g[i]; s[3] = w[i][3] * g[i]; }
    LDS_WAIT(); asm volatile("" ::: "memory");
    const int c = lane & 7;
#pragma unroll
    for (int j = 0; j < 4; ++j) { const int n = (lane >> 3) + 8 * j; const LAS float* s = scr + (8 * c) * 33 + n;
        u32x4 o; o.x = pk2(s[0 * 33], s[1 * 33]); o.y = pk2(s[2 * 33], s[3 * 33]); o.z = pk2(s[4 * 33], s[5 * 33]); o.w = pk2(s[6 * 33], s[7 * 33]);
        *(u32x4*)(WT + (size_t)(n0 + n) * K + k0 + 8 * c) = o; }
    LDS_WAIT(); asm volatile("" ::: "memory");
}
__device__ __forceinline__ void p0a_prologue(const Ctx& C, LAS unsigned char* lds, int gi, int ng, int tid, int wave, int lane) {
    LAS float* scr = (LAS float*)(lds + wave * 16384);
    const int gw = gi * 8 + wave, NGW = ng * 8;
    {
        const float* xp = karg<I_XP>(); const float* xs = karg<I_XS>(); const float* pp = karg<I_PP>(); const float* ps = karg<I_PS>();
#pragma unroll 1
        for (int m0 = 2 * gw; m0 < M; m0 += 2 * NGW) {
            f32x4 v[2][4], pv[2];
#pragma unroll
            for (int r = 0; r < 2; ++r) { const int m = m0 + r;
                const f32x4* xr = (const f32x4*)(m < MP ? xp + (size_t)m * D : xs + (size_t)(m - MP) * D) + lane;
#pragma unroll
                for (int j = 0; j < 4; ++j) v[r][j] = xr[64 * j];
                pv[r] = NT_LD((const f32x4*)(m < MP ? pp + (size_t)m * PLE : ps + (size_t)(m - MP) * PLE) + lane); }
#pragma unroll
            for (int r = 0; r < 2; ++r) { const int m = m0 + r; float s = 0.f;
#pragma unroll
                for (int j = 0; j < 4; ++j) s += (v[r][j][0] * v[r][j][0] + v[r][j][1] * v[r][j][1]) + (v[r][j][2] * v[r][j][2] + v[r][j][3] * v[r][j][3]);
                const float rstd = __builtin_amdgcn_rsqf(wave_sum(s) * (1.f / D) + EPS);
                const int rd = m < MP ? (m >> 13) : ((m - MP) >> 8), rj = m < MP ? (m & 8191) : 8192 + ((m - MP) & 255);
            u32x2* o8 = (u32x2*)((bf16*)(C.ws + WS_ACT + (size_t)rd * DOM_STRIDE + (size_t)row_grp(rj) * GRP_STRIDE + (WS_XN - WS_ACT) / 8) + (size_t)row_loc(rj) * D) + lane;
#pragma unroll
                for (int j = 0; j < 4; ++j) { u32x2 w; w.x = pk2(v[r][j][0] * rstd, v[r][j][1] * rstd); w.y = pk2(v[r][j][2] * rstd, v[r][j][3] * rstd); o8[64 * j] = w; }
                u32x2 w; w.x = pk2(pv[r][0], pv[r][1]); w.y = pk2(pv[r][2], pv[r][3]);
                *((u32x2*)((bf16*)(C.ws + WS_ACT + (size_t)rd * DOM_STRIDE + (size_t)row_grp(rj) * GRP_STRIDE + (WS_PB - WS_ACT) / 8) + (size_t)row_loc(rj) * PLE) + lane) = w; }
        }
    }
    for (int i = gi * 512 + tid; i < 2048 * 64; i += ng * 512) WSP(unsigned long long, WS_AGG)[i] = 0ull;
    for (int i = gi * 512 + tid; i < M; i += ng * 512) { WSP(float, WS_SS2)[i] = 0.f; WSP(float, WS_SS3)[i] = 0.f; }
    constexpr int I_IN = 16 * (NIN / 32), I_RG = 2 * 16;
#pragma unroll 1
    for (int it = gw; it < I_IN + 2 * I_RG; it += NGW) {
        int r = it;
        if (r < I_IN) { p0_transpose_item(karg<I_WIN>(), D, NIN, WSP(bf16, WS_WIN), karg<I_N1G>(), scr, r, lane); continue; } r -= I_IN;
        if (r < I_RG) { p0_transpose_item(karg<I_RGWA>() + (size_t)(r >> 1) * 4096, 64, 64, WSP(bf16, WS_WRGA) + (size_t)(r >> 1) * 4096, nullptr, scr, r & 1, lane); continue; } r -= I_RG;
        p0_transpose_item(karg<I_RGWX>() + (size_t)(r >> 1) * 4096, 64, 64, WSP(bf16, WS_WRGX) + (size_t)(r >> 1) * 4096, nullptr, scr, r & 1, lane);
    }
}
__device__ __forceinline__ void cache_shift(const Ctx& C, int gi, int ng, int tid) {
    {
        const float* ck = karg<I_CK>(); const float* cv = karg<I_CV>();
        const int gt = gi * 512 + tid, NGT = ng * 512;
        constexpr int NQ = 2 * 128 * 3968;
#pragma unroll 1
        for (int idx0 = gt; idx0 < NQ; idx0 += 4 * NGT) {
            f32x4 t[4];
#pragma unroll
            for (int u = 0; u < 4; ++u) { const int idx = idx0 + u * NGT; if (idx < NQ) { const int arr = idx >= 128 * 3968, r = idx - arr * 128 * 3968, b = r / 3968, e4 = r % 3968;
                t[u] = NT_LD((const f32x4*)(arr ? cv : ck) + (size_t)b * 4096 + 128 + e4); } }
#pragma unroll
            for (int u = 0; u < 4; ++u) { const int idx = idx0 + u * NGT; if (idx < NQ) { const int arr = idx >= 128 * 3968, r = idx - arr * 128 * 3968, b = r / 3968, e4 = r % 3968;
                NT_ST(t[u], (f32x4*)(C.out + (arr ? O_VS : O_KS)) + (size_t)b * 4096 + e4); } }
        }
    }
}
struct P0Item { const float* W; bf16* WT; const float* gain; int K, N, r; };
__device__ __forceinline__ void p0_item_load(const P0Item& d, int lane, f32x4 (&w)[8], float (&g)[8]) {
    const int nblk = d.N / 32, kb = d.r / nblk, nb = d.r % nblk, k0 = 64 * kb, n0 = 32 * nb, kl = lane >> 3, n4 = (lane & 7) * 4;
#pragma unroll
    for (int i = 0; i < 8; ++i) { w[i] = NT_LD((const f32x4*)(d.W + (size_t)(k0 + kl + 8 * i) * d.N + n0 + n4)); g[i] = d.gain ? d.gain[k0 + kl + 8 * i] : 1.f; }
}
__device__ __forceinline__ void p0_item_finish(const P0Item& d, int lane, LAS float* scr, const f32x4 (&w)[8], const float (&g)[8]) {
    const int nblk = d.N / 32, kb = d.r / nblk, nb = d.r % nblk, k0 = 64 * kb, n0 = 32 * nb, kl = lane >> 3, n4 = (lane & 7) * 4;
#pragma unroll
    for (int i = 0; i < 8; ++i) { LAS float* s = scr + (kl + 8 * i) * 33 + n4; s[0] = w[i][0] * g[i]; s[1] = w[i][1] * g[i]; s[2] = w[i][2] * g[i]; s[3] = w[i][3] * g[i]; }
    LDS_WAIT(); asm volatile("" ::: "memory");
    const int c = lane & 7;
#pragma unroll
    for (int j = 0; j < 4; ++j) { const int n = (lane >> 3) + 8 * j; const LAS float* s = scr + (8 * c) * 33 + n;
        u32x4 o; o.x = pk2(s[0 * 33], s[1 * 33]); o.y = pk2(s[2 * 33], s[3 * 33]); o.z = pk2(s[4 * 33], s[5 * 33]); o.w = pk2(s[6 * 33], s[7 * 33]);
        __builtin_amdgcn_raw_buffer_store_b128(o, __builtin_amdgcn_make_buffer_rsrc(d.WT, (short)0, 0x7fffffff, 0x00020000), (unsigned)(((n0 + n) * d.K + k0 + 8 * c) * 2), 0, 16); }
    LDS_WAIT(); asm volatile("" ::: "memory");
}
__device__ __forceinline__ void p0b_prologue(const Ctx& C, LAS unsigned char* lds, int gi, int ng, int it_begin, int it_end, int tid, int wave, int lane) {
    LAS float* scr = (LAS float*)(lds + wave * 16384);
    const int gw = gi * 8 + wave, NGW = ng * 8;
    constexpr int I_OA = 8 * 32, I_SQ = 16 * 32, I_UP = 16 * 128, I_DN = 64 * 32, I_PLE = 4 * 32;
    constexpr int NITEMS = I_OA + 3 * I_SQ + I_UP + I_DN + I_PLE;
#define P0B_DESC(d, it_) do { int r = (it_); \
        if (r < I_OA) { d.W = karg<I_WOA>(); d.K = QW; d.N = D; d.WT = WSP(bf16, WS_WOA); d.gain = nullptr; } else { r -= I_OA; \
        if (r < I_SQ) { d.W = karg<I_WOR>(); d.K = D; d.N = D; d.WT = WSP(bf16, WS_WOR); d.gain = nullptr; } else { r -= I_SQ; \
        if (r < I_SQ) { d.W = karg<I_WOUT>(); d.K = D; d.N = D; d.WT = WSP(bf16, WS_WOUT); d.gain = nullptr; } else { r -= I_SQ; \
        if (r < I_SQ) { d.W = karg<I_WPG>(); d.K = D; d.N = D; d.WT = WSP(bf16, WS_WPG); d.gain = karg<I_PNG>(); } else { r -= I_SQ; \
        if (r < I_UP) { d.W = karg<I_WUP>(); d.K = D; d.N = DFF; d.WT = WSP(bf16, WS_WUP); d.gain = karg<I_N2G>(); } else { r -= I_UP; \
        if (r < I_DN) { d.W = karg<I_WDN>(); d.K = DFF; d.N = D; d.WT = WSP(bf16, WS_WDN); d.gain = nullptr; } else { r -= I_DN; \
        d.W = karg<I_WPLE>(); d.K = PLE; d.N = D; d.WT = WSP(bf16, WS_WPLE); d.gain = nullptr; } } } } } } d.r = r; } while (0)
    if (it_end > NITEMS) it_end = NITEMS;
#pragma unroll 1
    for (int it = it_begin + gw; it < it_end; it += 2 * NGW) {
        P0Item d0, d1; f32x4 w0[8], w1[8]; float g0[8], g1[8];
        const bool two = it + NGW < it_end;
        P0B_DESC(d0, it); p0_item_load(d0, lane, w0, g0);
        if (two) { P0B_DESC(d1, it + NGW); p0_item_load(d1, lane, w1, g1); }
        p0_item_finish(d0, lane, scr, w0, g0);
        if (two) p0_item_finish(d1, lane, scr, w1, g1);
    }
#undef P0B_DESC
}

__device__ __forceinline__ int rel_bucket(int n) {
    if (n < 16) return n;
    const float v = __logf((float)n * (1.0f / 16.0f)) / 2.0794415416798357f * 16.0f;
    const int l = 16 + (int)v; return l < 31 ? l : 31;
}
template <int NDT, int U, bool WAIT>
__device__ __forceinline__ void v_read(unsigned vb, s16x4 (&lo)[NDT], s16x4 (&hi)[NDT]) {
    constexpr int T0 = 2 * U, T1 = (2 * U + 1 < 9) ? 2 * U + 1 : 2 * U;
    if constexpr (NDT == 4) {
        if constexpr (WAIT)
        asm volatile("ds_read_b64_tr_b16 %0, %8 offset:%9\n\tds_read_b64_tr_b16 %1, %8 offset:%10\n\tds_read_b64_tr_b16 %2, %8 offset:%11\n\tds_read_b64_tr_b16 %3, %8 offset:%12\n\t"
                     "ds_read_b64_tr_b16 %4, %8 offset:%13\n\tds_read_b64_tr_b16 %5, %8 offset:%14\n\tds_read_b64_tr_b16 %6, %8 offset:%15\n\tds_read_b64_tr_b16 %7, %8 offset:%16\n\ts_waitcnt lgkmcnt(0)"
                     : "=&v"(lo[0]), "=&v"(lo[1]), "=&v"(lo[2]), "=&v"(lo[3]), "=&v"(hi[0]), "=&v"(hi[1]), "=&v"(hi[2]), "=&v"(hi[3])
                     : "v"(vb), "n"(T0 * 2304), "n"(T0 * 2304 + 32), "n"(T0 * 2304 + 64), "n"(T0 * 2304 + 96), "n"(T1 * 2304), "n"(T1 * 2304 + 32), "n"(T1 * 2304 + 64), "n"(T1 * 2304 + 96) : "memory");
        else
        asm volatile("ds_read_b64_tr_b16 %0, %8 offset:%9\n\tds_read_b64_tr_b16 %1, %8 offset:%10\n\tds_read_b64_tr_b16 %2, %8 offset:%11\n\tds_read_b64_tr_b16 %3, %8 offset:%12\n\t"
                     "ds_read_b64_tr_b16 %4, %8 offset:%13\n\tds_read_b64_tr_b16 %5, %8 offset:%14\n\tds_read_b64_tr_b16 %6, %8 offset:%15\n\tds_read_b64_tr_b16 %7, %8 offset:%16"
                     : "=&v"(lo[0]), "=&v"(lo[1]), "=&v"(lo[2]), "=&v"(lo[3]), "=&v"(hi[0]), "=&v"(hi[1]), "=&v"(hi[2]), "=&v"(hi[3])
                     : "v"(vb), "n"(T0 * 2304), "n"(T0 * 2304 + 32), "n"(T0 * 2304 + 64), "n"(T0 * 2304 + 96), "n"(T1 * 2304), "n"(T1 * 2304 + 32), "n"(T1 * 2304 + 64), "n"(T1 * 2304 + 96) : "memory");
    } else {
        if constexpr (WAIT)
        asm volatile("ds_read_b64_tr_b16 %0, %2 offset:%3\n\tds_read_b64_tr_b16 %1, %2 offset:%4\n\ts_waitcnt lgkmcnt(0)"
                     : "=&v"(lo[0]), "=&v"(hi[0]) : "v"(vb), "n"(T0 * 2304), "n"(T1 * 2304) : "memory");
        else
        asm volatile("ds_read_b64_tr_b16 %0, %2 offset:%3\n\tds_read_b64_tr_b16 %1, %2 offset:%4"
                     : "=&v"(lo[0]), "=&v"(hi[0]) : "v"(vb), "n"(T0 * 2304), "n"(T1 * 2304) : "memory");
    }
}
template <int NDT, int U>
__device__ __forceinline__ void pv_mma(const f32x4 (&s)[9], const s16x4 (&lo)[NDT], const s16x4 (&hi)[NDT], f32x4 (&o)[NDT]) {
    constexpr int T0 = 2 * U, T1 = (2 * U + 1 < 9) ? 2 * U + 1 : 2 * U;
    u32x4 pw; pw.x = pk2(s[T0][0], s[T0][1]); pw.y = pk2(s[T0][2], s[T0][3]);
    if constexpr (2 * U + 1 < 9) { pw.z = pk2(s[T1][0], s[T1][1]); pw.w = pk2(s[T1][2], s[T1][3]); } else { pw.z = 0u; pw.w = 0u; }
    const bf16x8 pf = __builtin_bit_cast(bf16x8, pw);
#pragma unroll
    for (int d = 0; d < NDT; ++d) { const bf16x8 vf = __builtin_shufflevector(lo[d], hi[d], 0, 1, 2, 3, 4, 5, 6, 7); o[d] = MFMA16(vf, pf, o[d]); }
}
template <int NDT>
__device__ __forceinline__ void attn_core(const bf16x8 q0, const bf16x8 q1, const LAS unsigned char* Kl, unsigned vbase, int kt0, int qkey, int tmin, float sinkv, const LAS float* brow, int dt0, int fr, int fq, f32x4 (&o)[NDT]) {
    f32x4 s[9];
    const LAS unsigned char* kp = Kl + (16 * kt0 + fr) * 144 + fq * 16;
#pragma unroll
    for (int t = 0; t < 9; ++t) {
        const bf16x8 k0 = *(const LAS bf16x8*)(kp + t * 2304), k1 = *(const LAS bf16x8*)(kp + t * 2304 + 64);
        f32x4 a = (f32x4){0.f, 0.f, 0.f, 0.f};
        a = MFMA16(k0, q0, a); a = MFMA16(k1, q1, a);
        s[t] = a;
    }
    float mx = sinkv;
    const LAS float* bp = brow + (qkey - 16 * kt0 - 4 * fq + 16 - 3 - 128);
#pragma unroll
    for (int t = 0; t < 9; ++t) {
        const float tp = (kt0 + t < tmin) ? -1e30f : 0.f;
#pragma unroll
        for (int jj = 0; jj < 4; ++jj) { const float v = s[t][jj] + bp[128 - 16 * t + 3 - jj] + tp; s[t][jj] = v; mx = fmaxf(mx, v); }
    }
    mx = fmaxf(mx, __shfl_xor(mx, 16)); mx = fmaxf(mx, __shfl_xor(mx, 32));
    float l = 0.f;
#pragma unroll
    for (int t = 0; t < 9; ++t)
#pragma unroll
        for (int jj = 0; jj < 4; ++jj) { const float p = fexp(s[t][jj] - mx); s[t][jj] = p; l += p; }
    l += __shfl_xor(l, 16); l += __shfl_xor(l, 32);
    l += fexp(sinkv - mx);
    const float inv = __builtin_amdgcn_rcpf(l);
#pragma unroll
    for (int d = 0; d < NDT; ++d) o[d] = (f32x4){0.f, 0.f, 0.f, 0.f};
    const unsigned vb = vbase + (unsigned)((16 * kt0 + 4 * fq + (fr >> 2)) * 144 + 32 * dt0 + 8 * (fr & 3));
    {
        s16x4 l0[NDT], h0[NDT], l1[NDT], h1[NDT], l2[NDT], h2[NDT];
        v_read<NDT, 0, false>(vb, l0, h0); v_read<NDT, 1, false>(vb, l1, h1); v_read<NDT, 2, true>(vb, l2, h2); __builtin_amdgcn_sched_barrier(0);
        pv_mma<NDT, 0>(s, l0, h0, o); pv_mma<NDT, 1>(s, l1, h1, o); pv_mma<NDT, 2>(s, l2, h2, o);
        v_read<NDT, 3, false>(vb, l0, h0); v_read<NDT, 4, true>(vb, l1, h1); __builtin_amdgcn_sched_barrier(0);
        pv_mma<NDT, 3>(s, l0, h0, o); pv_mma<NDT, 4>(s, l1, h1, o);
    }
#pragma unroll
    for (int d = 0; d < NDT; ++d) o[d] = o[d] * inv;
}
constexpr int P2_K_OFF = 0, P2_V_OFF = 41472, P2_BIAS_OFF = 82944;
__device__ __forceinline__ void p2_bias_table(LAS unsigned char* lds, int tid) {
    const float* relb = karg<I_RELB>(); const float* sinks = karg<I_SINKS>();
    LAS float* bt = (LAS float*)(lds + P2_BIAS_OFF);
    for (int i = tid; i < 8 * 160; i += 512) { const int h = i / 160, d = i % 160 - 16; bt[i] = (d >= 0 && d <= 128) ? relb[rel_bucket(d) * 8 + h] : -1e30f; }
    if (tid < 8) bt[8 * 160 + tid] = sinks[tid];
    LDS_WAIT(); __syncthreads();
}
__device__ __forceinline__ void attn_prompt_item(const Ctx& C, LAS unsigned char* lds, unsigned ldsbase, int item, int tid, int wid, int lane) {
    const int kvh = item & 1, nb = (item >> 1) & 15, b = item >> 5, fr = lane & 15, fq = lane >> 4;
    __syncthreads();
#pragma unroll
    for (int i = 0; i < 4; ++i) { const int idx = tid + 512 * i, j = idx >> 3, ch = idx & 7, t = 128 * (nb - 1) + j;
        u32x4 kv = (u32x4){0u, 0u, 0u, 0u}, vv = (u32x4){0u, 0u, 0u, 0u};
        if (t >= 0) { const size_t off = (size_t)t * KVW + kvh * 64 + 8 * ch; kv = *(const u32x4*)(WSG(const bf16, WS_K, LR(b * SEQ)) + off); vv = *(const u32x4*)(WSG(const bf16, WS_V, LR(b * SEQ)) + off); }
        *(LAS u32x4*)(lds + P2_K_OFF + j * 144 + 16 * ch) = kv; *(LAS u32x4*)(lds + P2_V_OFF + j * 144 + 16 * ch) = vv; }
    LDS_WAIT(); __syncthreads();
    const LAS float* bt = (const LAS float*)(lds + P2_BIAS_OFF);
    const int rowb = LR(b * SEQ + nb * 128), row = row_loc(rowb) + 16 * wid + fr;
#pragma unroll 1
    for (int g = 0; g < 4; ++g) {
        const int h = 4 * kvh + g;
        const bf16* qp = WSG(const bf16, WS_QA, rowb) + (size_t)row * QW + h * 64 + 8 * fq;
        const bf16x8 q0 = *(const bf16x8*)qp, q1 = *(const bf16x8*)(qp + 32);
        f32x4 o[4];
        attn_core<4>(q0, q1, lds + P2_K_OFF, ldsbase + P2_V_OFF, wid, 128 + 16 * wid + fr, nb == 0 ? 8 : 0, bt[8 * 160 + h], bt + h * 160, 0, fr, fq, o);
        bf16* op = WSG(bf16, WS_QA, rowb) + (size_t)row * QW + h * 64 + 4 * fq;
#pragma unroll
        for (int d = 0; d < 4; ++d) { u32x2 w; w.x = pk2(o[d][0], o[d][1]); w.y = pk2(o[d][2], o[d][3]); *(u32x2*)(op + 16 * d) = w; }
    }
}
__device__ __forceinline__ void attn_sample_item(const Ctx& C, LAS unsigned char* lds, unsigned ldsbase, int b, int tid, int wid, int lane) {
    const int fr = lane & 15, fq = lane >> 4;
    const float* ck = karg<I_CK>(); const float* cv = karg<I_CV>();
    __syncthreads();
    for (int idx = tid; idx < 144 * 32; idx += 512) { const int j = idx >> 5, c4 = idx & 31, kvh = c4 >> 4, d0 = (c4 & 15) * 4;
        f32x4 kf = (f32x4){0.f, 0.f, 0.f, 0.f}, vf = (f32x4){0.f, 0.f, 0.f, 0.f};
        if (j < 128) { const size_t off = ((size_t)(b * 128 + j) * 2 + kvh) * 64 + d0; kf = *(const f32x4*)(ck + off); vf = *(const f32x4*)(cv + off); }
        else if (j < 132) { const int lr_ = LR(MP + 4 * b); const size_t off = (size_t)(row_loc(lr_) + j - 128) * KVW + kvh * 64 + d0; const u32x2 kw = *(const u32x2*)(WSG(const bf16, WS_K, lr_) + off), vw = *(const u32x2*)(WSG(const bf16, WS_V, lr_) + off);
            kf = (f32x4){bflo(kw.x), bfhi(kw.x), bflo(kw.y), bfhi(kw.y)}; vf = (f32x4){bflo(vw.x), bfhi(vw.x), bflo(vw.y), bfhi(vw.y)}; }
        u32x2 kw, vw; kw.x = pk2(kf[0], kf[1]); kw.y = pk2(kf[2], kf[3]); vw.x = pk2(vf[0], vf[1]); vw.y = pk2(vf[2], vf[3]);
        *(LAS u32x2*)(lds + P2_K_OFF + (kvh * 144 + j) * 144 + 2 * d0) = kw; *(LAS u32x2*)(lds + P2_V_OFF + (kvh * 144 + j) * 144 + 2 * d0) = vw; }
    const int kvh = wid >> 2, dt = wid & 3, i = fr >> 2, g = fr & 3, h = 4 * kvh + g, rowb = LR(MP + 4 * b), row = row_loc(rowb) + i;
    const bf16* qp = WSG(const bf16, WS_QA, rowb) + (size_t)row * QW + h * 64 + 8 * fq;
    const bf16x8 q0 = *(const bf16x8*)qp, q1 = *(const bf16x8*)(qp + 32);
    VM_WAIT(); LDS_WAIT(); __syncthreads();
    const LAS float* bt = (const LAS float*)(lds + P2_BIAS_OFF);
    f32x4 o[1];
    attn_core<1>(q0, q1, lds + P2_K_OFF + kvh * 144 * 144, ldsbase + P2_V_OFF + kvh * 144 * 144, 0, 128 + i, 0, bt[8 * 160 + h], bt + h * 160, dt, fr, fq, o);
    u32x2 w; w.x = pk2(o[0][0], o[0][1]); w.y = pk2(o[0][2], o[0][3]);
    *(u32x2*)(WSG(bf16, WS_QA, rowb) + (size_t)row * QW + h * 64 + 16 * dt + 4 * fq) = w;
}

constexpr int RG_XC_OFF = 0, RG_HS_OFF = 36864, RG_TOT_OFF = 36864 + 69632;
__device__ __forceinline__ void rg_gate(float rp, float ip, float xv, float ba, float bx, float csp, float& a, float& bt) {
    const float r = fsigmoid(rp + ba), i = fsigmoid(ip + bx), la = csp * r;
    a = fexp(la);
    const float x2 = la + la;
    const float tay = -x2 * (1.f + x2 * 0.5f * (1.f + x2 * (1.f / 3.f) * (1.f + x2 * 0.25f * (1.f + x2 * 0.2f * (1.f + x2 * (1.f / 6.f))))));
    const float om = x2 > -0.25f ? tay : 1.f - a * a;
    bt = __builtin_amdgcn_sqrtf(om) * (i * xv);
}
struct RgW { bf16x8 wa[2], wx[2], idf[2]; float ba, bx, csp; };
__device__ __forceinline__ void rg_load_w(const Ctx& C, RgW& w, int cb, int eg, int fr, int fq) {
    const bf16* pa = WSP(const bf16, WS_WRGA) + (size_t)(cb * 64 + 16 * eg + fr) * 64 + 8 * fq;
    const bf16* px = WSP(const bf16, WS_WRGX) + (size_t)(cb * 64 + 16 * eg + fr) * 64 + 8 * fq;
#pragma unroll
    for (int ks = 0; ks < 2; ++ks) { w.wa[ks] = *(const bf16x8*)(pa + 32 * ks); w.wx[ks] = *(const bf16x8*)(px + 32 * ks);
        bf16x8 id;
#pragma unroll
        for (int jj = 0; jj < 8; ++jj) id[jj] = (32 * ks + 8 * fq + jj == 16 * eg + fr) ? (short)0x3F80 : (short)0;
        w.idf[ks] = id; }
    const int ch = 64 * cb + 16 * eg + fr;
    w.ba = karg<I_RGBA>()[ch]; w.bx = karg<I_RGBX>()[ch];
    w.csp = -8.0f * log1pf(__expf(-karg<I_RGLAM>()[ch]));
}
__device__ __forceinline__ void rglru_prompt_loop(const Ctx& C, LAS unsigned char* lds, int tid, int wid, int lane) {
    int item = (C.G == 128) ? 64 * (C.c >> 6) + 16 * (C.c & 3) + ((C.c >> 2) & 15) : C.c; if (item >= 512) return;
    const int fr = lane & 15, fq = lane >> 4, eg = wid & 3, th = wid >> 2, o8 = tid & 7, tq = tid >> 3;
    LAS unsigned char* XC = lds + RG_XC_OFF; LAS float* HS = (LAS float*)(lds + RG_HS_OFF); LAS float* TOT = (LAS float*)(lds + RG_TOT_OFF);
    unsigned long long* agg = WSP(unsigned long long, WS_AGG);
    unsigned* flags = WSP(unsigned, WS_FLAGS);
    RgW W; f32x4 cw[4][2], cbv[2]; int cur_bcb = -1;
    u32x4 xr[7], gr[4];
#define RG_LOAD_XR(it) do { const int _c = (it) >> 6, _b = 4 * C.dom + (((it) >> 4) & 3), _cb = (it) & 15; \
        _Pragma("unroll") for (int j = 0; j < 7; ++j) { const int tt = _c * 256 + 4 * tq - 3 + j; \
            xr[j] = *(const u32x4*)(WSG(const bf16, WS_XR, LR(_b * SEQ)) + (size_t)(tt < 0 ? 0 : tt) * D + 64 * _cb + 8 * o8); } } while (0)
#define RG_LOAD_GR(it) do { const int _c = (it) >> 6, _b = 4 * C.dom + (((it) >> 4) & 3), _cb = (it) & 15; \
        _Pragma("unroll") for (int q = 0; q < 4; ++q) gr[q] = *(const u32x4*)(WSG(const bf16, WS_GR, LR(_b * SEQ)) + (size_t)(_c * 256 + 4 * tq + q) * D + 64 * _cb + 8 * o8); } while (0)
    RG_LOAD_XR(item); RG_LOAD_GR(item);
#pragma unroll 1
    for (;;) {
        const int cidx = item >> 6, b = 4 * C.dom + ((item >> 4) & 3), cb = item & 15, bcb = b * 16 + cb, ch = 64 * cb + 16 * eg + fr, t0 = cidx * 256;
        const int nitem = item + C.G;
        if (bcb != cur_bcb) {
            cur_bcb = bcb; rg_load_w(C, W, cb, eg, fr, fq);
            const float* convw = karg<I_CONVW>() + 64 * cb + 8 * o8; const float* convb = karg<I_CONVB>() + 64 * cb + 8 * o8;
            cbv[0] = *(const f32x4*)convb; cbv[1] = *(const f32x4*)(convb + 4);
#pragma unroll
            for (int j = 0; j < 4; ++j) { cw[j][0] = *(const f32x4*)(convw + j * D); cw[j][1] = *(const f32x4*)(convw + j * D + 4); }
        }
        __syncthreads();
        {
            f32x4 xf[7][2];
#pragma unroll
            for (int j = 0; j < 7; ++j) { const float z = (t0 + 4 * tq - 3 + j >= 0) ? 1.f : 0.f; const u32x4 xv = xr[j];
                xf[j][0] = (f32x4){bflo(xv.x), bfhi(xv.x), bflo(xv.y), bfhi(xv.y)} * z; xf[j][1] = (f32x4){bflo(xv.z), bfhi(xv.z), bflo(xv.w), bfhi(xv.w)} * z; }
#pragma unroll
            for (int q = 0; q < 4; ++q) {
                f32x4 x0 = cbv[0], x1 = cbv[1];
#pragma unroll
                for (int j = 0; j < 4; ++j) { x0 += cw[j][0] * xf[q + j][0]; x1 += cw[j][1] * xf[q + j][1]; }
                u32x4 w; w.x = pk2(x0[0], x0[1]); w.y = pk2(x0[2], x0[3]); w.z = pk2(x1[0], x1[1]); w.w = pk2(x1[2], x1[3]);
                *(LAS u32x4*)(XC + (4 * tq + q) * 144 + 16 * o8) = w;
            }
        }
        LDS_WAIT(); __syncthreads();
        if (nitem < 512) RG_LOAD_XR(nitem);
        float av[2][4][4], bv[2][4][4], Ae[2], Be[2], Ag[2], Bg[2];
#pragma unroll
        for (int g2 = 0; g2 < 2; ++g2) {
            float Ai = 1.f, Bi = 0.f;
            const LAS unsigned char* ap = XC + (128 * th + 64 * g2 + 16 * (fr >> 2) + (fr & 3)) * 144 + 16 * fq;
#pragma unroll
            for (int m = 0; m < 4; ++m) {
                const bf16x8 a0 = *(const LAS bf16x8*)(ap + m * 576), a1 = *(const LAS bf16x8*)(ap + m * 576 + 64);
                f32x4 rp = (f32x4){0.f, 0.f, 0.f, 0.f}, ip = rp, xv = rp;
                rp = MFMA16(a0, W.wa[0], rp); rp = MFMA16(a1, W.wa[1], rp);
                ip = MFMA16(a0, W.wx[0], ip); ip = MFMA16(a1, W.wx[1], ip);
                xv = MFMA16(a0, W.idf[0], xv); xv = MFMA16(a1, W.idf[1], xv);
#pragma unroll
                for (int jj = 0; jj < 4; ++jj) { rg_gate(rp[jj], ip[jj], xv[jj], W.ba, W.bx, W.csp, av[g2][m][jj], bv[g2][m][jj]); Bi = av[g2][m][jj] * Bi + bv[g2][m][jj]; Ai *= av[g2][m][jj]; }
            }
            { const float Ap = __shfl_up(Ai, 16), Bp = __shfl_up(Bi, 16); if (fq >= 1) { Bi = Ai * Bp + Bi; Ai = Ai * Ap; } }
            { const float Ap = __shfl_up(Ai, 32), Bp = __shfl_up(Bi, 32); if (fq >= 2) { Bi = Ai * Bp + Bi; Ai = Ai * Ap; } }
            { const float Ap = __shfl_up(Ai, 16), Bp = __shfl_up(Bi, 16); Ae[g2] = fq ? Ap : 1.f; Be[g2] = fq ? Bp : 0.f; }
            Ag[g2] = __shfl(Ai, 48 + fr); Bg[g2] = __shfl(Bi, 48 + fr);
        }
        const float Aw = Ag[1] * Ag[0], Bw = Ag[1] * Bg[0] + Bg[1];
        if (fq == 0) { TOT[(th * 64 + 16 * eg + fr) * 2] = Aw; TOT[(th * 64 + 16 * eg + fr) * 2 + 1] = Bw; }
        LDS_WAIT(); __syncthreads();
        const float A0 = TOT[(16 * eg + fr) * 2], B0 = TOT[(16 * eg + fr) * 2 + 1], A1 = TOT[(64 + 16 * eg + fr) * 2], B1 = TOT[(64 + 16 * eg + fr) * 2 + 1];
        if (th == 1 && fq == 0) { const float Ac = A1 * A0, Hc = A1 * B0 + B1;
            __hip_atomic_store(agg + (size_t)(cidx * 128 + bcb) * 64 + 16 * eg + fr, ((unsigned long long)__float_as_uint(Hc) << 32) | __float_as_uint(Ac), __ATOMIC_RELAXED, __HIP_MEMORY_SCOPE_AGENT); }
        VM_WAIT(); __syncthreads();
        if (tid == 0) __hip_atomic_store(flags + cidx * 128 + bcb, 1u, __ATOMIC_RELAXED, __HIP_MEMORY_SCOPE_AGENT);
        float hc = 0.f;
        if (cidx > 0) {
            unsigned sp = 0;
            for (;;) { const unsigned f = (lane < cidx) ? __hip_atomic_load(flags + lane * 128 + bcb, __ATOMIC_RELAXED, __HIP_MEMORY_SCOPE_AGENT) : 1u;
                if (__all(f != 0u)) break;
                __builtin_amdgcn_s_sleep(1); if (++sp > (1u << 20)) break; }
            unsigned long long w[7];
#pragma unroll
            for (int j = 0; j < 7; ++j) w[j] = (j < cidx) ? __hip_atomic_load(agg + (size_t)(j * 128 + bcb) * 64 + 16 * eg + fr, __ATOMIC_RELAXED, __HIP_MEMORY_SCOPE_AGENT) : 0ull;
#pragma unroll
            for (int j = 0; j < 7; ++j) if (j < cidx) hc = __uint_as_float((unsigned)w[j]) * hc + __uint_as_float((unsigned)(w[j] >> 32));
        }
        const float hmid = A0 * hc + B0;
        float hin = th ? hmid : hc;
#pragma unroll
        for (int g2 = 0; g2 < 2; ++g2) {
            float hl = Ae[g2] * hin + Be[g2];
#pragma unroll
            for (int m = 0; m < 4; ++m)
#pragma unroll
                for (int jj = 0; jj < 4; ++jj) { hl = av[g2][m][jj] * hl + bv[g2][m][jj]; HS[(128 * th + 64 * g2 + 16 * fq + 4 * m + jj) * 68 + 16 * eg + fr] = hl; }
            hin = Ag[g2] * hin + Bg[g2];
        }
        if (cidx == 7 && th == 0 && fq == 0) C.out[O_HP + (size_t)b * D + ch] = A1 * hmid + B1;
        LDS_WAIT(); __syncthreads();
#pragma unroll
        for (int q = 0; q < 4; ++q) {
            const int tl = 4 * tq + q;
            const f32x4 h0 = *(const LAS f32x4*)(HS + tl * 68 + 8 * o8), h1 = *(const LAS f32x4*)(HS + tl * 68 + 8 * o8 + 4);
            const u32x4 g = gr[q];
            st_bf16x8(WSG(bf16, WS_GR, LR(b * SEQ)) + (size_t)(t0 + tl) * D + 64 * cb + 8 * o8, h0 * (f32x4){bflo(g.x), bfhi(g.x), bflo(g.y), bfhi(g.y)}, h1 * (f32x4){bflo(g.z), bfhi(g.z), bflo(g.w), bfhi(g.w)});
        }
        if (nitem >= 512) break;
        RG_LOAD_GR(nitem);
        item = nitem;
    }
#undef RG_LOAD_XR
#undef RG_LOAD_GR
}
__device__ __forceinline__ void rglru_sample_item(const Ctx& C, LAS unsigned char* lds, int cb, int bg, int tid, int wid, int lane) {
    const int fr = lane & 15, fq = lane >> 4, eg = wid & 3, th = wid >> 2, ch = 64 * cb + 16 * eg + fr;
    LAS unsigned char* XC = lds + RG_XC_OFF; LAS float* HS = (LAS float*)(lds + RG_HS_OFF);
    RgW W; rg_load_w(C, W, cb, eg, fr, fq);
    const int o8 = tid & 7, tl = tid >> 3, bb = 16 * bg + (tl >> 2), ii = tl & 3;
    __syncthreads();
    {
        const float* convw = karg<I_CONVW>(); const float* convb = karg<I_CONVB>(); const float* sconv = karg<I_SCONV>();
        float xc[8];
#pragma unroll
        for (int e = 0; e < 8; ++e) xc[e] = convb[64 * cb + 8 * o8 + e];
#pragma unroll
        for (int j = 0; j < 4; ++j) { const int tt = ii - 3 + j; float xin[8];
            if (tt >= 0) { const u32x4 xv = *(const u32x4*)(WSG(const bf16, WS_XR, LR(MP + 64 * bg)) + (size_t)(2048 + 4 * (tl >> 2) + tt) * D + 64 * cb + 8 * o8);
                xin[0] = bflo(xv.x); xin[1] = bfhi(xv.x); xin[2] = bflo(xv.y); xin[3] = bfhi(xv.y); xin[4] = bflo(xv.z); xin[5] = bfhi(xv.z); xin[6] = bflo(xv.w); xin[7] = bfhi(xv.w); }
            else { const float* sp = sconv + (size_t)(bb * 3 + ii + j) * D + 64 * cb + 8 * o8; const f32x4 s0 = *(const f32x4*)sp, s1 = *(const f32x4*)(sp + 4);
                xin[0] = s0[0]; xin[1] = s0[1]; xin[2] = s0[2]; xin[3] = s0[3]; xin[4] = s1[0]; xin[5] = s1[1]; xin[6] = s1[2]; xin[7] = s1[3]; }
            const f32x4 w0 = *(const f32x4*)(convw + j * D + 64 * cb + 8 * o8), w1 = *(const f32x4*)(convw + j * D + 64 * cb + 8 * o8 + 4);
#pragma unroll
            for (int e = 0; e < 4; ++e) { xc[e] += w0[e] * xin[e]; xc[4 + e] += w1[e] * xin[4 + e]; } }
        u32x4 w; w.x = pk2(xc[0], xc[1]); w.y = pk2(xc[2], xc[3]); w.z = pk2(xc[4], xc[5]); w.w = pk2(xc[6], xc[7]);
        *(LAS u32x4*)(XC + tl * 144 + 16 * o8) = w;
    }
    LDS_WAIT(); __syncthreads();
    {
        const float* sh = karg<I_SH>();
#pragma unroll
        for (int mm = 0; mm < 2; ++mm) {
            const int m = 2 * th + mm, bq = 16 * bg + 4 * m + fq;
            const LAS unsigned char* ap = XC + (16 * m + fr) * 144 + 16 * fq;
            const bf16x8 a0 = *(const LAS bf16x8*)ap, a1 = *(const LAS bf16x8*)(ap + 64);
            f32x4 rp = (f32x4){0.f, 0.f, 0.f, 0.f}, ip = rp, xv = rp;
            rp = MFMA16(a0, W.wa[0], rp); rp = MFMA16(a1, W.wa[1], rp);
            ip = MFMA16(a0, W.wx[0], ip); ip = MFMA16(a1, W.wx[1], ip);
            xv = MFMA16(a0, W.idf[0], xv); xv = MFMA16(a1, W.idf[1], xv);
            float h = sh[(size_t)bq * D + ch];
#pragma unroll
            for (int jj = 0; jj < 4; ++jj) { float a, bt; rg_gate(rp[jj], ip[jj], xv[jj], W.ba, W.bx, W.csp, a, bt); h = a * h + bt; HS[(16 * m + 4 * fq + jj) * 68 + 16 * eg + fr] = h; }
            C.out[O_HS + (size_t)bq * D + ch] = h;
        }
    }
    LDS_WAIT(); __syncthreads();
    {
        const f32x4 h0 = *(const LAS f32x4*)(HS + tl * 68 + 8 * o8), h1 = *(const LAS f32x4*)(HS + tl * 68 + 8 * o8 + 4);
        bf16* gp = WSG(bf16, WS_GR, LR(MP + 64 * bg)) + (size_t)(2048 + tl) * D + 64 * cb + 8 * o8;
        f32x4 g0, g1; ld_bf16x8(gp, g0, g1);
        st_bf16x8(gp, h0 * g0, h1 * g1);
    }
}
__device__ __forceinline__ void p2_phase(const Ctx& C, LAS unsigned char* lds, unsigned ldsbase, unsigned* scnt, int tid, int wid, int lane) {
    rglru_prompt_loop(C, lds, tid, wid, lane);
    __syncthreads();
    p2_bias_table(lds, tid);
#pragma unroll 1
    for (int it = C.c; it < 128; it += C.G) { const int itg = (C.G == 128) ? 32 * (it & 3) + (it >> 2) : it;
        attn_prompt_item(C, lds, ldsbase, (4 * C.dom + (itg >> 5)) * 32 + (itg & 31), tid, wid, lane); }
    if (tid == 0) { unsigned sp = 0; while (__hip_atomic_load(scnt, __ATOMIC_RELAXED, __HIP_MEMORY_SCOPE_AGENT) < 19u) { __builtin_amdgcn_s_sleep(2); if (++sp > (1u << 22)) break; }
        __builtin_amdgcn_fence(__ATOMIC_ACQUIRE, "agent"); VM_WAIT(); }
    __syncthreads();
    for (int vb0 = C.c; vb0 < 128; vb0 += C.G) {
        const int vb = (C.G == 128) ? (((vb0 >> 2) < 16) ? 16 * (vb0 & 3) + (vb0 >> 2) : 64 + 16 * (vb0 & 3) + ((vb0 >> 2) - 16)) : vb0;
        if (vb >= 64) attn_sample_item(C, lds, ldsbase, 64 * C.dom + vb - 64, tid, wid, lane);
        else { __syncthreads(); rglru_sample_item(C, lds, vb & 15, 4 * C.dom + (vb >> 4), tid, wid, lane); }
    }
    __syncthreads();
}

__global__ void __launch_bounds__(512, 2) mk_fwd(Args args) {
    extern __shared__ __attribute__((aligned(16))) unsigned char lds_raw[];
    LAS unsigned char* lds = (LAS unsigned char*)lds_raw;
    const unsigned ldsbase = (unsigned)(size_t)lds_raw;
    const int wid = __builtin_amdgcn_readfirstlane((int)threadIdx.x >> 6);
#define FRESH_IDS const int lane = lane_fresh(), tid = wid * 64 + lane
    Ctx C;
    C.out = args.out; C.ws = args.ws; C.p0 = nullptr; C.p1 = nullptr;
    const int NG = gridDim.x;
    C.G = NG >> 1; C.c = blockIdx.x >> 1; C.dom = blockIdx.x & 1;
    C.wd = args.ws + WS_ACT + (size_t)C.dom * DOM_STRIDE;
    const int vcu = (NG % 8 == 0) ? (int)(blockIdx.x % 8) * (NG / 8) + (int)blockIdx.x / 8 : (int)blockIdx.x;
    { FRESH_IDS; for (int u = tid; u < (LDS_BYTES - 131072) / 4; u += 512) ((LAS unsigned*)(lds + 131072))[u] = 0u; }
    __syncthreads();
    const int lo = args.ph_lo, hi = args.ph_hi;
    unsigned* bar_all = (unsigned*)(args.ws + WS_CTL);
    unsigned* bar = bar_all + XCD_BAR_WORDS * (1 + C.dom);
    unsigned* ev = bar_all + 64;
    volatile LAS unsigned* bst_all = (volatile LAS unsigned*)(lds + MISC_OFF) + 8;
    volatile LAS unsigned* bst = (volatile LAS unsigned*)(lds + MISC_OFF) + 12;
    const bool grp = (C.G == 128);
    unsigned* gbar = (unsigned*)(args.ws + WS_GBAR) + XCD_BAR_WORDS * (4 * C.dom + (C.c & 3));
    volatile LAS unsigned* bst_g = (volatile LAS unsigned*)(lds + MISC_OFF) + 16;
    if (hi - lo > 1) { xcd_barrier_post(bar_all, wid); xcd_barrier_post(bar, wid); if (grp) xcd_barrier_post(gbar, wid); }
#define IN(k) (lo <= (k) && (k) < hi)
#define SEAM(k) do { if (IN(k) && IN((k) + 1)) xcd_barrier(bar, bst, (unsigned)C.G, wid); } while (0)
#define GSEAM(k) do { if (IN(k) && IN((k) + 1)) { if (grp) xcd_barrier(gbar, bst_g, 32u, wid, true); else xcd_barrier(bar, bst, (unsigned)C.G, wid); } } while (0)
    if (IN(0)) {
        { FRESH_IDS; p0a_prologue(C, lds, vcu, NG, tid, wid, lane); }
        if (IN(1)) xcd_barrier(bar_all, bst_all, (unsigned)NG, wid);
        if (grp) {
            const int q = 4 * C.dom + (C.c & 3);
            const int st = q <= 1 ? 0 : q == 2 ? 123 : q == 3 ? 390 : q == 4 ? 830 : q == 5 ? 1484 : q == 6 ? 2424 : 3794;
            const int en = q == 0 ? 0 : q == 1 ? 123 : q == 2 ? 390 : q == 3 ? 830 : q == 4 ? 1484 : q == 5 ? 2424 : q == 6 ? 3794 : (1 << 30);
            if (q > 0) {
                { FRESH_IDS; p0b_prologue(C, lds, C.c >> 2, 32, st, en, tid, wid, lane); }
                VM_WAIT(); __syncthreads();
                if (wid == 0 && lane_fresh() == 0) __hip_atomic_fetch_add(ev, 1u, __ATOMIC_RELAXED, __HIP_MEMORY_SCOPE_AGENT);
            }
        } else if (C.dom == 1) {
            { FRESH_IDS; p0b_prologue(C, lds, C.c, C.G, 0, 1 << 30, tid, wid, lane); }
            VM_WAIT(); __syncthreads();
            if (wid == 0 && lane_fresh() == 0) __hip_atomic_fetch_add(ev, 1u, __ATOMIC_RELAXED, __HIP_MEMORY_SCOPE_AGENT);
        }
    }
    unsigned* scnt = bar_all + 80 + C.dom;
    if (IN(1)) { C.p0 = karg<I_QG>(); C.p1 = karg<I_KG>();
        const int ns = gemm_phase<PH_IN>(lds, C, wid);
        if (ns > 0 && wid == 0 && lane_fresh() == 0) __hip_atomic_fetch_add(scnt, (unsigned)ns, __ATOMIC_RELAXED, __HIP_MEMORY_SCOPE_AGENT);
        GSEAM(1); }
    if (IN(2)) { { FRESH_IDS; p2_phase(C, lds, ldsbase, scnt, tid, wid, lane); } GSEAM(2); }
    if (IN(3) && IN(0)) {
        if (wid == 0 && lane_fresh() == 0) { unsigned sp = 0; while (__hip_atomic_load(ev, __ATOMIC_RELAXED, __HIP_MEMORY_SCOPE_AGENT) < (grp ? 224u : (unsigned)C.G)) { __builtin_amdgcn_s_sleep(2); if (++sp > (1u << 22)) break; }
            __builtin_amdgcn_fence(__ATOMIC_ACQUIRE, "agent"); VM_WAIT(); }
        __syncthreads();
    }
    if (IN(3)) { gemm_phase<PH_MIX>(lds, C, wid); GSEAM(3); }
    if (IN(4)) { C.p0 = karg<I_XP>(); C.p1 = karg<I_XS>();
        gemm_phase<PH_OUT>(lds, C, wid); GSEAM(4); }
    if (IN(5)) {
        gemm_phase<PH_UP>(lds, C, wid);
        GSEAM(5); }
    if (IN(6)) { gemm_phase<PH_DOWN>(lds, C, wid); GSEAM(6); }
    if (IN(7)) { gemm_phase<PH_PLE>(lds, C, wid); if (C.dom == 0) { FRESH_IDS; cache_shift(C, C.c, C.G, tid); } }
#undef FRESH_IDS
#undef IN
#undef SEAM
#undef GSEAM
}

extern "C" void kernel_launch(void* const* d_in, const int* in_sizes, int n_in, void* d_out, int out_size, void* d_ws, size_t ws_size, hipStream_t stream) {
    static int grid = 0;
    if (grid == 0) {
        if (n_in != 30 || ws_size < WS_END) { fprintf(stderr, "kernel_launch: built for 30 inputs and >= %zu bytes of workspace; got n_in %d, ws %zu\n", (size_t)WS_END, n_in, ws_size); grid = -1; return; }
        int dev = 0, cus = 0, per_cu = 0;
        if (hipGetDevice(&dev) != hipSuccess || hipDeviceGetAttribute(&cus, hipDeviceAttributeMultiprocessorCount, dev) != hipSuccess) { grid = -1; return; }
        if (hipFuncSetAttribute((const void*)mk_fwd, hipFuncAttributeMaxDynamicSharedMemorySize, LDS_BYTES) != hipSuccess) { fprintf(stderr, "kernel_launch: hipFuncSetAttribute failed\n"); grid = -1; return; }
        if (hipOccupancyMaxActiveBlocksPerMultiprocessor(&per_cu, (const void*)mk_fwd, 512, LDS_BYTES) != hipSuccess || per_cu < 1) fprintf(stderr, "kernel_launch: occupancy query reports %d\n", per_cu);
        (void)hipGetLastError();
        grid = cus & ~1;
    }
    if (grid < 0) return;
    (void)hipMemsetAsync((char*)d_ws + WS_CTL, 0, CTL_ZERO_BYTES, stream);
    Args a{};
    for (int i = 0; i < 30; ++i) a.in[i] = (const float*)d_in[i];
    a.out = (float*)d_out; a.ws = (unsigned char*)d_ws;
#if MK_LAUNCHES == 1
    a.ph_lo = 0; a.ph_hi = 8;
    hipLaunchKernelGGL(mk_fwd, dim3(grid), dim3(512), LDS_BYTES, stream, a);
#else
    for (int ph = 0; ph < 8; ++ph) { a.ph_lo = ph; a.ph_hi = ph + 1; hipLaunchKernelGGL(mk_fwd, dim3(grid), dim3(512), LDS_BYTES, stream, a); }
#endif
}
```

Before: 670.7 us.

## Use nontemporal loads/stores, skip L2 writeback at first barrier, restructure priority and event wait

Many global loads and stores move to nontemporal or buffer-store variants so streamed data bypasses or avoids polluting cache. The first global barrier skips the L2 writeback, relying on the prologue's buffer stores and atomics instead. The s_setprio raise now covers the whole wait-and-MMA section instead of each MMA group, and the event wait is folded into the phase-2 seam barrier. The redundant WS_AGG zeroing loop is removed. Skipping the writeback and moving the event wait carry coherence risks if the stores are not visible across XCDs.

```diff
diff --git a/kernel.hip b/kernel.hip
--- a/kernel.hip
+++ b/kernel.hip
@@ -78,7 +78,7 @@
     }
     nloc = mine > 0u ? mine : 1u; nx = cnt > 0u ? cnt : 1u;
 }
-__device__ __forceinline__ void xcd_barrier(unsigned* bar, volatile LAS unsigned* st, unsigned ng, int wid, bool inner = false) {
+__device__ __forceinline__ void xcd_barrier(unsigned* bar, volatile LAS unsigned* st, unsigned ng, int wid, bool inner = false, bool skip_wb = false) {
     asm volatile("s_waitcnt vmcnt(0)" ::: "memory");
     __syncthreads();
     if (wid == 0 && lane_fresh() == 0) {
@@ -90,7 +90,7 @@
         const unsigned old = xb_add(&bar[XB_XSUB(x)], 1u);
         const unsigned gen = old / nloc;
         if (old + 1u == (gen + 1u) * nloc) {
-            if (inner && nx == 1u) asm volatile("buffer_inv sc1\n\ts_waitcnt vmcnt(0)" ::: "memory");
+            if (skip_wb || (inner && nx == 1u)) asm volatile("buffer_inv sc1\n\ts_waitcnt vmcnt(0)" ::: "memory");
             else asm volatile("buffer_wbl2 sc1\n\tbuffer_inv sc1\n\ts_waitcnt vmcnt(0)" ::: "memory");
             const unsigned og = xb_add(&bar[XB_TOP], 1u);
             const unsigned tg = og / nx;
@@ -209,11 +209,11 @@
                 if (rowu < MP) { const int b = rowu >> 11, tu = rowu & 2047;
                     if (tu >= SEQ - 128) { float* w = C.out + (isk ? O_KP : O_VP) + ((size_t)(b * 128 + tu - (SEQ - 128)) * 128 + ccu) + l128;
 #pragma unroll
-                        for (int bj = 0; bj < 2; ++bj) { *(f32x4*)(w + 32 * bj) = v[bj][0]; *(f32x4*)(w + 32 * bj + 4) = v[bj][1]; } } }
+                        for (int bj = 0; bj < 2; ++bj) { NT_ST(v[bj][0], (f32x4*)(w + 32 * bj)); NT_ST(v[bj][1], (f32x4*)(w + 32 * bj + 4)); } } }
                 else { const int bu = (rowu - MP) >> 2;
                     float* w = C.out + (isk ? O_KS : O_VS) + ((size_t)(bu * 128 + 124) * 128 + ccu) + (unsigned)((fr >> 2) * 16384 + (fr & 3) * 128 + 8 * fq);
 #pragma unroll
-                    for (int bj = 0; bj < 2; ++bj) { *(f32x4*)(w + 32 * bj) = v[bj][0]; *(f32x4*)(w + 32 * bj + 4) = v[bj][1]; } }
+                    for (int bj = 0; bj < 2; ++bj) { NT_ST(v[bj][0], (f32x4*)(w + 32 * bj)); NT_ST(v[bj][1], (f32x4*)(w + 32 * bj + 4)); } }
             }
         } else if (c64 < 1792) {
             const int ccu = c64 - 768;
@@ -223,11 +223,11 @@
             if (rowu < MP) { const int b = rowu >> 11, tu = rowu & 2047;
                 if (tu == SEQ - 16 && fr >= 13) { float* w = C.out + O_CP + ((size_t)(b * 3 - 13) * D + ccu) + l1k;
 #pragma unroll
-                    for (int bj = 0; bj < 2; ++bj) { *(f32x4*)(w + 32 * bj) = v[bj][0]; *(f32x4*)(w + 32 * bj + 4) = v[bj][1]; } } }
+                    for (int bj = 0; bj < 2; ++bj) { NT_ST(v[bj][0], (f32x4*)(w + 32 * bj)); NT_ST(v[bj][1], (f32x4*)(w + 32 * bj + 4)); } } }
             else { const int bu = (rowu - MP) >> 2;
                 if ((fr & 3) >= 1) { float* w = C.out + O_CS + ((size_t)(bu * 3 - 1) * D + ccu) + (unsigned)((fr >> 2) * 3 * D + (fr & 3) * D + 8 * fq);
 #pragma unroll
-                    for (int bj = 0; bj < 2; ++bj) { *(f32x4*)(w + 32 * bj) = v[bj][0]; *(f32x4*)(w + 32 * bj + 4) = v[bj][1]; } } }
+                    for (int bj = 0; bj < 2; ++bj) { NT_ST(v[bj][0], (f32x4*)(w + 32 * bj)); NT_ST(v[bj][1], (f32x4*)(w + 32 * bj + 4)); } } }
         } else {
             const bool isg = c64 < 2816; size_t off; int ccu;
             if (isg) { off = WS_GR; ccu = c64 - 1792; } else if (c64 < 3840) { off = WS_SGA; ccu = c64 - 2816; } else { off = WS_SGR; ccu = c64 - 3840; }
@@ -321,7 +321,7 @@
 #pragma unroll
         for (int r = 0; r < 8; ++r)
 #pragma unroll
-            for (int bj = 0; bj < 2; ++bj) a[r][bj] = *(const u32x4*)(WSG(const bf16, WS_SGA, LROWU(r)) + (size_t)row_loc(LROWU(r)) * D + c64 + l1k + bj * sgn);
+            for (int bj = 0; bj < 2; ++bj) a[r][bj] = NT_LD((const u32x4*)(WSG(const bf16, WS_SGA, LROWU(r)) + (size_t)row_loc(LROWU(r)) * D + c64 + l1k + bj * sgn));
 #pragma unroll
         for (int r = 0; r < 8; ++r) {
 #pragma unroll
@@ -335,7 +335,7 @@
 #pragma unroll
             for (int q = 0; q < 4; ++q)
 #pragma unroll
-                for (int bj = 0; bj < 2; ++bj) { g[q][bj] = *(const u32x4*)(WSG(const bf16, WS_G2, LROWU(b4 + q)) + (size_t)row_loc(LROWU(b4 + q)) * D + c64 + l1k + bj * sgn); s[q][bj] = *(const u32x4*)(WSG(const bf16, WS_SGR, LROWU(b4 + q)) + (size_t)row_loc(LROWU(b4 + q)) * D + c64 + l1k + bj * sgn); }
+                for (int bj = 0; bj < 2; ++bj) { g[q][bj] = NT_LD((const u32x4*)(WSG(const bf16, WS_G2, LROWU(b4 + q)) + (size_t)row_loc(LROWU(b4 + q)) * D + c64 + l1k + bj * sgn)); s[q][bj] = NT_LD((const u32x4*)(WSG(const bf16, WS_SGR, LROWU(b4 + q)) + (size_t)row_loc(LROWU(b4 + q)) * D + c64 + l1k + bj * sgn)); }
 #pragma unroll
             for (int q = 0; q < 4; ++q) { const int r = b4 + q;
 #pragma unroll
@@ -396,7 +396,7 @@
 #pragma unroll
             for (int q = 0; q < 4; ++q) { rs[q] = (WSP(const float, WS_SS3) + ROWU(b4 + q))[fr];
 #pragma unroll
-                for (int bj = 0; bj < 2; ++bj) { p[q][bj] = NT_LD((const u32x4*)(WSG(const bf16, WS_PE, LROWU(b4 + q)) + (size_t)row_loc(LROWU(b4 + q)) * D + c64 + l1k + bj * sgn)); x[q][bj] = *(const u32x4*)(WSG(const bf16, WS_X1B, LROWU(b4 + q)) + (size_t)row_loc(LROWU(b4 + q)) * D + c64 + l1k + bj * sgn); } }
+                for (int bj = 0; bj < 2; ++bj) { p[q][bj] = NT_LD((const u32x4*)(WSG(const bf16, WS_PE, LROWU(b4 + q)) + (size_t)row_loc(LROWU(b4 + q)) * D + c64 + l1k + bj * sgn)); x[q][bj] = NT_LD((const u32x4*)(WSG(const bf16, WS_X1B, LROWU(b4 + q)) + (size_t)row_loc(LROWU(b4 + q)) * D + c64 + l1k + bj * sgn)); } }
 #pragma unroll
             for (int q = 0; q < 4; ++q) { const int r = b4 + q; const float k = rstd_of(rs[q]); float* dst = C.out + (size_t)ROWU(r) * D + c64 + l1k;
 #pragma unroll
@@ -486,9 +486,9 @@
     const unsigned xldsw = (unsigned)wid * 256u;
 #define PG8_XSTAGE(b, gbase, v) do { if constexpr (XT) __builtin_amdgcn_global_load_lds((const unsigned*)((const char*)(gbase) + (v)), (LAS unsigned*)(lds + XA_OFF + (b) * 2048 + xldsw), 4, 0, 0); } while (0)
 #define PG8_LDX(b) do { if constexpr (XT) { Xt[0] = *(const LAS bf16x8*)(lds + XA_OFF + (b) * 2048 + xoffr); Xt[1] = *(const LAS bf16x8*)(lds + XA_OFF + (b) * 2048 + xoffr + 1024); } } while (0)
-#define PG8_XMMA() do { if constexpr (XT) { __builtin_amdgcn_s_setprio(1); \
+#define PG8_XMMA() do { if constexpr (XT) { \
         _Pragma("unroll") for (int n = 0; n < 2; ++n) _Pragma("unroll") for (int k = 0; k < 2; ++k) accx[n] = __builtin_amdgcn_mfma_f32_16x16x32_bf16(B0[n][k], Xt[k], accx[n], 0, 0, 0); \
-        __builtin_amdgcn_s_setprio(0); } } while (0)
+        } } while (0)
 #define XVOFF(u) ((unsigned)((xRC >> 8) * (u).K + (xRC & 255)) * 2u + (unsigned)((2048 - 248 * (((u).lrow0 >> 8) & 7)) * (u).K * 2))
 #define PG8_SA(b, h) (((b) * 2 + (h)) * HTB)
 #define PG8_SB(b, h) ((4 + (b) * 2 + (h)) * HTB)
@@ -497,8 +497,9 @@
         __builtin_amdgcn_global_load_lds((const unsigned*)((const char*)(gbase) + (d1) + (v0)), (LAS unsigned*)(lds + (bufoff) + ldsw + 8192), 16, 0, 0); } while (0)
 #define PG8_LDA(dst, b, h) do { _Pragma("unroll") for (int m = 0; m < 4; ++m) _Pragma("unroll") for (int k = 0; k < 2; ++k) dst[m][k] = *(const LAS bf16x8*)(lds + PG8_SA(b, h) + aoff + m * 2048 + k * 1024); } while (0)
 #define PG8_LDB(dst, b, h) do { _Pragma("unroll") for (int n = 0; n < 2; ++n) _Pragma("unroll") for (int k = 0; k < 2; ++k) dst[n][k] = *(const LAS bf16x8*)(lds + PG8_SB(b, 0) + ((h) ? boff1 : boff0) + n * 2048 + k * 1024); } while (0)
-#define PG8_MMA(ai, bj, At, Bt) do { __builtin_amdgcn_s_setprio(1); _Pragma("unroll") for (int m = 0; m < 4; ++m) _Pragma("unroll") for (int n = 0; n < 2; ++n) _Pragma("unroll") for (int k = 0; k < 2; ++k) \
-        acc[ai][bj][m][n] = __builtin_amdgcn_mfma_f32_16x16x32_bf16(Bt[n][k], At[m][k], acc[ai][bj][m][n], 0, 0, 0); __builtin_amdgcn_s_setprio(0); } while (0)
+#define PG8_MMA(ai, bj, At, Bt) do { _Pragma("unroll") for (int m = 0; m < 4; ++m) _Pragma("unroll") for (int n = 0; n < 2; ++n) _Pragma("unroll") for (int k = 0; k < 2; ++k) \
+        acc[ai][bj][m][n] = __builtin_amdgcn_mfma_f32_16x16x32_bf16(Bt[n][k], At[m][k], acc[ai][bj][m][n], 0, 0, 0); } while (0)
+#define PG8_PRIO(p) __builtin_amdgcn_s_setprio(p)
 #define PG8_WAIT_V(n) asm volatile("s_waitcnt vmcnt(" #n ")" ::: "memory")
 #define PG8_WAIT_LOOP() do { if constexpr (XT) PG8_WAIT_V(9); else PG8_WAIT_V(8); } while (0)
 #define PG8_WAIT_L(n) asm volatile("s_waitcnt lgkmcnt(" #n ")" ::: "memory")
@@ -542,13 +543,13 @@
             const unsigned xhA = last ? nhA : hA, xhB = last ? nhB : hB;
             const unsigned xvX = last ? nvX : vX;
             PG8_LDB(B0, 0, 0); PG8_LDB(B1, 0, 1); PG8_SCHED; PG8_LDA(At, 0, 0); PG8_STAGE(PG8_SA(1, 1), a1 + hA, vA0, hA >> 1); PG8_XSTAGE(1, a1, vX);
-            PG8_WAIT_LOOP(); PG8_WAIT_L(0); PG8_BAR; PG8_MMA(0, 0, At, B0); PG8_MMA(0, 1, At, B1); PG8_BAR; PG8_SCHED;
+            PG8_PRIO(1); PG8_WAIT_LOOP(); PG8_WAIT_L(0); PG8_BAR; PG8_MMA(0, 0, At, B0); PG8_MMA(0, 1, At, B1); PG8_PRIO(0); PG8_BAR; PG8_SCHED;
             PG8_LDA(At, 0, 1); PG8_LDX(0); PG8_STAGE(PG8_SB(0, 0), b2, xB0, xhB * 4u); PG8_STAGE(PG8_SB(0, 1), b2 + xhB, xB0, xhB * 4u); PG8_STAGE(PG8_SA(0, 0), a2, xA0, xhA >> 1);
-            PG8_WAIT_LOOP(); PG8_WAIT_L(0); PG8_BAR; PG8_MMA(1, 0, At, B0); PG8_MMA(1, 1, At, B1); PG8_XMMA(); PG8_BAR; PG8_SCHED;
+            PG8_PRIO(1); PG8_WAIT_LOOP(); PG8_WAIT_L(0); PG8_BAR; PG8_MMA(1, 0, At, B0); PG8_MMA(1, 1, At, B1); PG8_XMMA(); PG8_PRIO(0); PG8_BAR; PG8_SCHED;
             PG8_LDB(B0, 1, 0); PG8_LDB(B1, 1, 1); PG8_SCHED; PG8_LDA(At, 1, 0); PG8_STAGE(PG8_SA(0, 1), a2 + xhA, xA0, xhA >> 1); PG8_XSTAGE(0, a2, xvX);
-            PG8_WAIT_LOOP(); PG8_WAIT_L(0); PG8_BAR; PG8_MMA(0, 0, At, B0); PG8_MMA(0, 1, At, B1); PG8_BAR; PG8_SCHED;
+            PG8_PRIO(1); PG8_WAIT_LOOP(); PG8_WAIT_L(0); PG8_BAR; PG8_MMA(0, 0, At, B0); PG8_MMA(0, 1, At, B1); PG8_PRIO(0); PG8_BAR; PG8_SCHED;
             PG8_LDA(At, 1, 1); PG8_LDX(1); PG8_STAGE(PG8_SB(1, 0), b3, xB0, xhB * 4u); PG8_STAGE(PG8_SB(1, 1), b3 + xhB, xB0, xhB * 4u); PG8_STAGE(PG8_SA(1, 0), a3, xA0, xhA >> 1);
-            PG8_WAIT_LOOP(); PG8_WAIT_L(0); PG8_BAR; PG8_MMA(1, 0, At, B0); PG8_MMA(1, 1, At, B1); PG8_XMMA(); PG8_BAR; PG8_SCHED;
+            PG8_PRIO(1); PG8_WAIT_LOOP(); PG8_WAIT_L(0); PG8_BAR; PG8_MMA(1, 0, At, B0); PG8_MMA(1, 1, At, B1); PG8_XMMA(); PG8_PRIO(0); PG8_BAR; PG8_SCHED;
         }
         if (wr == 0) PG8_BAR;
         const int el = lane_fresh(), efr = el & 15, efq = el >> 4;
@@ -580,6 +581,7 @@
 #undef PG8_LDA
 #undef PG8_LDB
 #undef PG8_MMA
+#undef PG8_PRIO
 #undef PG8_WAIT_V
 #undef PG8_WAIT_L
 #undef PG8_BAR
@@ -599,7 +601,7 @@
 #pragma unroll
     for (int j = 0; j < 4; ++j) { const int n = (lane >> 3) + 8 * j; const LAS float* s = scr + (8 * c) * 33 + n;
         u32x4 o; o.x = pk2(s[0 * 33], s[1 * 33]); o.y = pk2(s[2 * 33], s[3 * 33]); o.z = pk2(s[4 * 33], s[5 * 33]); o.w = pk2(s[6 * 33], s[7 * 33]);
-        *(u32x4*)(WT + (size_t)(n0 + n) * K + k0 + 8 * c) = o; }
+        __builtin_amdgcn_raw_buffer_store_b128(o, __builtin_amdgcn_make_buffer_rsrc(WT, (short)0, 0x7fffffff, 0x00020000), (unsigned)(((n0 + n) * K + k0 + 8 * c) * 2), 0, 16); }
     LDS_WAIT(); asm volatile("" ::: "memory");
 }
 __device__ __forceinline__ void p0a_prologue(const Ctx& C, LAS unsigned char* lds, int gi, int ng, int tid, int wave, int lane) {
@@ -614,7 +616,7 @@
             for (int r = 0; r < 2; ++r) { const int m = m0 + r;
                 const f32x4* xr = (const f32x4*)(m < MP ? xp + (size_t)m * D : xs + (size_t)(m - MP) * D) + lane;
 #pragma unroll
-                for (int j = 0; j < 4; ++j) v[r][j] = xr[64 * j];
+                for (int j = 0; j < 4; ++j) v[r][j] = NT_LD(xr + 64 * j);
                 pv[r] = NT_LD((const f32x4*)(m < MP ? pp + (size_t)m * PLE : ps + (size_t)(m - MP) * PLE) + lane); }
 #pragma unroll
             for (int r = 0; r < 2; ++r) { const int m = m0 + r; float s = 0.f;
@@ -624,13 +626,12 @@
                 const int rd = m < MP ? (m >> 13) : ((m - MP) >> 8), rj = m < MP ? (m & 8191) : 8192 + ((m - MP) & 255);
             u32x2* o8 = (u32x2*)((bf16*)(C.ws + WS_ACT + (size_t)rd * DOM_STRIDE + (size_t)row_grp(rj) * GRP_STRIDE + (WS_XN - WS_ACT) / 8) + (size_t)row_loc(rj) * D) + lane;
 #pragma unroll
-                for (int j = 0; j < 4; ++j) { u32x2 w; w.x = pk2(v[r][j][0] * rstd, v[r][j][1] * rstd); w.y = pk2(v[r][j][2] * rstd, v[r][j][3] * rstd); o8[64 * j] = w; }
+                for (int j = 0; j < 4; ++j) { u32x2 w; w.x = pk2(v[r][j][0] * rstd, v[r][j][1] * rstd); w.y = pk2(v[r][j][2] * rstd, v[r][j][3] * rstd); __builtin_amdgcn_raw_buffer_store_b64(w, __builtin_amdgcn_make_buffer_rsrc(C.ws, (short)0, 0x7fffffff, 0x00020000), (unsigned)((unsigned char*)(o8 + 64 * j) - C.ws), 0, 16); }
                 u32x2 w; w.x = pk2(pv[r][0], pv[r][1]); w.y = pk2(pv[r][2], pv[r][3]);
-                *((u32x2*)((bf16*)(C.ws + WS_ACT + (size_t)rd * DOM_STRIDE + (size_t)row_grp(rj) * GRP_STRIDE + (WS_PB - WS_ACT) / 8) + (size_t)row_loc(rj) * PLE) + lane) = w; }
-        }
-    }
-    for (int i = gi * 512 + tid; i < 2048 * 64; i += ng * 512) WSP(unsigned long long, WS_AGG)[i] = 0ull;
-    for (int i = gi * 512 + tid; i < M; i += ng * 512) { WSP(float, WS_SS2)[i] = 0.f; WSP(float, WS_SS3)[i] = 0.f; }
+                __builtin_amdgcn_raw_buffer_store_b64(w, __builtin_amdgcn_make_buffer_rsrc(C.ws, (short)0, 0x7fffffff, 0x00020000), (unsigned)((unsigned char*)((u32x2*)((bf16*)(C.ws + WS_ACT + (size_t)rd * DOM_STRIDE + (size_t)row_grp(rj) * GRP_STRIDE + (WS_PB - WS_ACT) / 8) + (size_t)row_loc(rj) * PLE) + lane) - C.ws), 0, 16); }
+        }
+    }
+    for (int i = gi * 512 + tid; i < M; i += ng * 512) { __hip_atomic_store(WSP(float, WS_SS2) + i, 0.f, __ATOMIC_RELAXED, __HIP_MEMORY_SCOPE_AGENT); __hip_atomic_store(WSP(float, WS_SS3) + i, 0.f, __ATOMIC_RELAXED, __HIP_MEMORY_SCOPE_AGENT); }
     constexpr int I_IN = 16 * (NIN / 32), I_RG = 2 * 16;
 #pragma unroll 1
     for (int it = gw; it < I_IN + 2 * I_RG; it += NGW) {
@@ -816,7 +817,7 @@
     __syncthreads();
     for (int idx = tid; idx < 144 * 32; idx += 512) { const int j = idx >> 5, c4 = idx & 31, kvh = c4 >> 4, d0 = (c4 & 15) * 4;
         f32x4 kf = (f32x4){0.f, 0.f, 0.f, 0.f}, vf = (f32x4){0.f, 0.f, 0.f, 0.f};
-        if (j < 128) { const size_t off = ((size_t)(b * 128 + j) * 2 + kvh) * 64 + d0; kf = *(const f32x4*)(ck + off); vf = *(const f32x4*)(cv + off); }
+        if (j < 128) { const size_t off = ((size_t)(b * 128 + j) * 2 + kvh) * 64 + d0; kf = NT_LD((const f32x4*)(ck + off)); vf = NT_LD((const f32x4*)(cv + off)); }
         else if (j < 132) { const int lr_ = LR(MP + 4 * b); const size_t off = (size_t)(row_loc(lr_) + j - 128) * KVW + kvh * 64 + d0; const u32x2 kw = *(const u32x2*)(WSG(const bf16, WS_K, lr_) + off), vw = *(const u32x2*)(WSG(const bf16, WS_V, lr_) + off);
             kf = (f32x4){bflo(kw.x), bfhi(kw.x), bflo(kw.y), bfhi(kw.y)}; vf = (f32x4){bflo(vw.x), bfhi(vw.x), bflo(vw.y), bfhi(vw.y)}; }
         u32x2 kw, vw; kw.x = pk2(kf[0], kf[1]); kw.y = pk2(kf[2], kf[3]); vw.x = pk2(vf[0], vf[1]); vw.y = pk2(vf[2], vf[3]);
@@ -1060,7 +1061,7 @@
 #define GSEAM(k) do { if (IN(k) && IN((k) + 1)) { if (grp) xcd_barrier(gbar, bst_g, 32u, wid, true); else xcd_barrier(bar, bst, (unsigned)C.G, wid); } } while (0)
     if (IN(0)) {
         { FRESH_IDS; p0a_prologue(C, lds, vcu, NG, tid, wid, lane); }
-        if (IN(1)) xcd_barrier(bar_all, bst_all, (unsigned)NG, wid);
+        if (IN(1)) xcd_barrier(bar_all, bst_all, (unsigned)NG, wid, false, true);
         if (grp) {
             const int q = 4 * C.dom + (C.c & 3);
             const int st = q <= 1 ? 0 : q == 2 ? 123 : q == 3 ? 390 : q == 4 ? 830 : q == 5 ? 1484 : q == 6 ? 2424 : 3794;
@@ -1081,12 +1082,9 @@
         const int ns = gemm_phase<PH_IN>(lds, C, wid);
         if (ns > 0 && wid == 0 && lane_fresh() == 0) __hip_atomic_fetch_add(scnt, (unsigned)ns, __ATOMIC_RELAXED, __HIP_MEMORY_SCOPE_AGENT);
         GSEAM(1); }
-    if (IN(2)) { { FRESH_IDS; p2_phase(C, lds, ldsbase, scnt, tid, wid, lane); } GSEAM(2); }
-    if (IN(3) && IN(0)) {
-        if (wid == 0 && lane_fresh() == 0) { unsigned sp = 0; while (__hip_atomic_load(ev, __ATOMIC_RELAXED, __HIP_MEMORY_SCOPE_AGENT) < (grp ? 224u : (unsigned)C.G)) { __builtin_amdgcn_s_sleep(2); if (++sp > (1u << 22)) break; }
-            __builtin_amdgcn_fence(__ATOMIC_ACQUIRE, "agent"); VM_WAIT(); }
-        __syncthreads();
-    }
+    if (IN(2)) { { FRESH_IDS; p2_phase(C, lds, ldsbase, scnt, tid, wid, lane); }
+        if (IN(3) && IN(0) && wid == 0 && lane_fresh() == 0) { unsigned sp = 0; while (__hip_atomic_load(ev, __ATOMIC_RELAXED, __HIP_MEMORY_SCOPE_AGENT) < (grp ? 224u : (unsigned)C.G)) { __builtin_amdgcn_s_sleep(2); if (++sp > (1u << 22)) break; } }
+        GSEAM(2); }
     if (IN(3)) { gemm_phase<PH_MIX>(lds, C, wid); GSEAM(3); }
     if (IN(4)) { C.p0 = karg<I_XP>(); C.p1 = karg<I_XS>();
         gemm_phase<PH_OUT>(lds, C, wid); GSEAM(4); }
```

Result: faster. 648.6 us (-3.3%).
